# Performance work log

Measured on AMD Instinct MI355X. Metric: run time of the kernel, lower is better.

The kernel has to match this reference:

```python
"""Hybrid decoder block: parallel forgetting-attention (FoX) and sliding-window GQA-with-sinks
branches merged by per-channel sigmoid gates (Griffin-style), followed by a dense SwiGLU FFN.

Inputs:
  x            (BATCH, SEQ, D_MODEL)  residual stream
  norm1_g      (DEPTH, D_MODEL)       pre-mixer RMSNorm gain
  w_in         (DEPTH, D_MODEL, W_IN) single combined input projection (FoX q/k/v/forget, SWA q/k/v, 2 branch gates)
  b_forget     (DEPTH, H_A)           FoX forget-gate bias
  attn_sinks   (DEPTH, H_B)           per-head sink logits of the SWA branch
  rel_bias     (NUM_BUCKETS, H_B)     T5 relative-position bias table, shared by all layers
  w_branch_a   (DEPTH, H_A*DH_A, D_MODEL) FoX branch -> D_MODEL
  w_branch_b   (DEPTH, H_B*DH_B, D_MODEL) SWA branch -> D_MODEL
  w_out        (DEPTH, D_MODEL, D_MODEL)  single output projection of the merged mixer
  norm2_g      (DEPTH, D_MODEL)       pre-FFN RMSNorm gain
  w_ffn_gate, w_ffn_up (DEPTH, D_MODEL, D_FF); w_ffn_down (DEPTH, D_FF, D_MODEL)
  final_g      (D_MODEL,)             final RMSNorm gain
Output: (BATCH, SEQ, D_MODEL)
"""
import jax, jax.numpy as jnp
from jax import lax
import numpy as np

D_MODEL = 4096
BATCH = 4
SEQ = 4096
DEPTH = 1

H_A = 16
DH_A = 128
H_B = 32
HKV_B = 4
G_B = H_B // HKV_B
DH_B = 64
WINDOW = 128
NUM_BUCKETS = 32
MAX_DISTANCE = 128
BLOCK = 128
D_FF = ((8 * D_MODEL // 3 + 255) // 256) * 256
EPS = 1e-6

W_QA = H_A * DH_A
W_KA = H_A * DH_A
W_VA = H_A * DH_A
W_FA = H_A
W_QB = H_B * DH_B
W_KB = HKV_B * DH_B
W_VB = HKV_B * DH_B
W_GA = D_MODEL
W_GB = D_MODEL
W_IN = W_QA + W_KA + W_VA + W_FA + W_QB + W_KB + W_VB + W_GA + W_GB


def rms_norm(x, g):
    xf = x.astype(jnp.float32)
    y = xf * lax.rsqrt(jnp.mean(xf * xf, axis=-1, keepdims=True) + EPS)
    return (y * g.astype(jnp.float32)).astype(x.dtype)


def t5_bucket(dist):
    max_exact = NUM_BUCKETS // 2
    small = dist < max_exact
    large = max_exact + (np.log(np.maximum(dist, 1) / max_exact) / np.log(MAX_DISTANCE / max_exact)
                         * (NUM_BUCKETS - max_exact)).astype(np.int64)
    large = np.minimum(large, NUM_BUCKETS - 1)
    return np.where(small, dist, large)


def band_geometry(n_blocks):
    ql = np.arange(BLOCK)[:, None]
    kl = np.arange(2 * BLOCK)[None, :]
    dist = ql + BLOCK - kl
    in_window = (dist >= 0) & (dist < WINDOW)
    key_global = np.arange(n_blocks)[:, None, None] * BLOCK - BLOCK + kl[None]
    mask = in_window[None] & (key_global >= 0)
    bucket = t5_bucket(np.clip(dist, 0, None))
    return jnp.asarray(mask), jnp.asarray(bucket.astype(np.int32))


def forgetting_attention(q, k, v, f_logit):
    B, S, H, D = q.shape
    n_blocks = S // BLOCK
    log_f = jax.nn.log_sigmoid(f_logit.astype(jnp.float32))
    c = lax.cumsum(log_f, axis=1).transpose(0, 2, 1)
    key_pos = jnp.arange(S)
    scale = D ** -0.5

    def one_block(i):
        start = i * BLOCK
        q_blk = lax.dynamic_slice_in_dim(q, start, BLOCK, axis=1)
        c_q = lax.dynamic_slice_in_dim(c, start, BLOCK, axis=2)
        s = jnp.einsum('bqhd,bkhd->bhqk', q_blk, k, preferred_element_type=jnp.float32) * scale
        s = s + c_q[..., None] - c[:, :, None, :]
        q_pos = start + jnp.arange(BLOCK)
        causal = key_pos[None, :] <= q_pos[:, None]
        p = jax.nn.softmax(jnp.where(causal, s, -jnp.inf), axis=-1)
        return jnp.einsum('bhqk,bkhd->bqhd', p.astype(v.dtype), v)

    out = lax.map(one_block, jnp.arange(n_blocks))
    return out.transpose(1, 0, 2, 3, 4).reshape(B, S, H * D)


def sliding_window_sink_attention(q, k, v, sinks, rel_bias):
    B, S = q.shape[:2]
    n_blocks = S // BLOCK
    mask, bucket = band_geometry(n_blocks)
    bias = rel_bias.astype(jnp.float32)[bucket].transpose(2, 0, 1).reshape(HKV_B, G_B, BLOCK, 2 * BLOCK)
    qb = q.reshape(B, n_blocks, BLOCK, HKV_B, G_B, DH_B)

    def band(t):
        tp = jnp.pad(t, ((0, 0), (BLOCK, 0), (0, 0), (0, 0))).reshape(B, n_blocks + 1, BLOCK, HKV_B, DH_B)
        return jnp.concatenate([tp[:, :-1], tp[:, 1:]], axis=2)

    kb, vb = band(k), band(v)
    s = jnp.einsum('bnqhgd,bnkhd->bnhgqk', qb, kb, preferred_element_type=jnp.float32) * (DH_B ** -0.5)
    s = jnp.where(mask[None, :, None, None], s + bias, -jnp.inf)
    sink = sinks.astype(jnp.float32).reshape(1, 1, HKV_B, G_B, 1, 1)
    m = jnp.maximum(jnp.max(s, axis=-1, keepdims=True), sink)
    p = jnp.exp(s - m)
    p = p / (jnp.sum(p, axis=-1, keepdims=True) + jnp.exp(sink - m))
    o = jnp.einsum('bnhgqk,bnkhd->bnqhgd', p.astype(v.dtype), vb)
    return o.reshape(B, S, H_B * DH_B)


def setup_inputs(seed: int = 0) -> dict:
    key = jax.random.key(seed)
    ks = jax.random.split(key, 16)
    f32 = jnp.float32

    def w(k, shape, fan_in):
        return jax.random.normal(k, shape, f32) * (fan_in ** -0.5)

    return {
        "x": jax.random.normal(ks[0], (BATCH, SEQ, D_MODEL), f32),
        "norm1_g": 1.0 + 0.02 * jax.random.normal(ks[1], (DEPTH, D_MODEL), f32),
        "w_in": w(ks[2], (DEPTH, D_MODEL, W_IN), D_MODEL),
        "b_forget": 0.1 * jax.random.normal(ks[3], (DEPTH, H_A), f32),
        "attn_sinks": 0.5 * jax.random.normal(ks[4], (DEPTH, H_B), f32),
        "rel_bias": 0.1 * jax.random.normal(ks[5], (NUM_BUCKETS, H_B), f32),
        "w_branch_a": w(ks[6], (DEPTH, H_A * DH_A, D_MODEL), H_A * DH_A),
        "w_branch_b": w(ks[7], (DEPTH, H_B * DH_B, D_MODEL), H_B * DH_B),
        "w_out": w(ks[8], (DEPTH, D_MODEL, D_MODEL), D_MODEL),
        "norm2_g": 1.0 + 0.02 * jax.random.normal(ks[9], (DEPTH, D_MODEL), f32),
        "w_ffn_gate": w(ks[10], (DEPTH, D_MODEL, D_FF), D_MODEL),
        "w_ffn_up": w(ks[11], (DEPTH, D_MODEL, D_FF), D_MODEL),
        "w_ffn_down": w(ks[12], (DEPTH, D_FF, D_MODEL), D_FF),
        "final_g": 1.0 + 0.02 * jax.random.normal(ks[13], (D_MODEL,), f32),
    }


def reference(x, norm1_g, w_in, b_forget, attn_sinks, rel_bias, w_branch_a, w_branch_b,
              w_out, norm2_g, w_ffn_gate, w_ffn_up, w_ffn_down, final_g):
    B, S, _ = x.shape
    split_at = list(np.cumsum([W_QA, W_KA, W_VA, W_FA, W_QB, W_KB, W_VB, W_GA])[:])
    for l in range(DEPTH):
        h = rms_norm(x, norm1_g[l])
        proj = jnp.einsum('bsd,dn->bsn', h, w_in[l])
        qa, ka, va, fa, qb, kb, vb, ga, gb = jnp.split(proj, split_at, axis=-1)
        qa = qa.reshape(B, S, H_A, DH_A)
        ka = ka.reshape(B, S, H_A, DH_A)
        va = va.reshape(B, S, H_A, DH_A)
        fa = fa + b_forget[l]
        qb = qb.reshape(B, S, HKV_B, G_B, DH_B)
        kb = kb.reshape(B, S, HKV_B, DH_B)
        vb = vb.reshape(B, S, HKV_B, DH_B)

        ya = jnp.einsum('bsc,cd->bsd', forgetting_attention(qa, ka, va, fa), w_branch_a[l])
        yb = jnp.einsum('bsc,cd->bsd', sliding_window_sink_attention(qb, kb, vb, attn_sinks[l], rel_bias),
                        w_branch_b[l])
        mixed = jax.nn.sigmoid(ga) * ya + jax.nn.sigmoid(gb) * yb
        x = x + jnp.einsum('bsd,de->bse', mixed, w_out[l])

        h = rms_norm(x, norm2_g[l])
        hidden = jax.nn.silu(jnp.einsum('bsd,df->bsf', h, w_ffn_gate[l])) * jnp.einsum('bsd,df->bsf', h, w_ffn_up[l])
        x = x + jnp.einsum('bsf,fd->bsd', hidden, w_ffn_down[l])
    return rms_norm(x, final_g)
```

## Files before the change

kernel.hip:

```cpp
#include <hip/hip_runtime.h>
#include <cstdio>
#include <cstdint>

namespace pg8 {
#define PG8_LAS __attribute__((address_space(3)))
typedef unsigned short bf16_t;
typedef short bf16x8 __attribute__((ext_vector_type(8)));
typedef float f32x4 __attribute__((ext_vector_type(4)));
typedef unsigned u32x4 __attribute__((ext_vector_type(4)));
typedef int i32x4 __attribute__((ext_vector_type(4)));
constexpr int BM = 256, BK = 64, HALF = 128, HTB = HALF * BK * 2  , STAGE_BYTES = 8 * HTB, NXCD = 8, WGM = 8;

__host__ __device__ __forceinline__ int lds_byte(int r, int c) { const int st = (r >> 4) * 2 + (c >> 5), rr = r & 15, cc = c & 31, ob = rr * 64 + cc * 2; return st * 1024 + (ob ^ (((ob >> 9) & 1) << 5)); }
__host__ __device__ __forceinline__ void stage_rc(int b, int& R, int& C) { const int st = b / 1024, sb = b % 1024, swz = sb ^ (((sb >> 9) & 1) << 5); R = (st >> 1) * 16 + swz / 64; C = (st & 1) * 32 + (swz % 64) / 2; }
__host__ __device__ __forceinline__ int perm32(int rho) { const int n = rho >> 4, i = rho & 15; return 8 * (i >> 2) + 4 * n + (i & 3); }

struct Unit { int pm, pn, src; };
struct Gemm { const bf16_t* A; const bf16_t* Bt; int M, N, K; const bf16_t* A2; const bf16_t* Bt2; };

struct StaticOrder {
    int nM, nN, nwg, G, c;
    __host__ __device__ void init(int M, int N, int G_, int c_) { nM = M / BM; nN = N / BM; nwg = nM * nN; G = G_; c = c_; }
    __host__ __device__ bool next(int i, Unit& u) const {
        const long L = (long)i * G + c; if (L >= nwg) return false;
        int wgid = (int)L; { const int q = nwg / NXCD, r = nwg % NXCD, xcd = wgid % NXCD, off = wgid / NXCD; wgid = (xcd < r ? xcd * (q + 1) : r * (q + 1) + (xcd - r) * q) + off; }
        const int nig = WGM * nN, gid = wgid / nig, fm = gid * WGM, gsz = (nM - fm) < WGM ? (nM - fm) : WGM;
        u.pm = fm + ((wgid % nig) % gsz); u.pn = (wgid % nig) / gsz; u.src = 0; return true;
    }
    __device__ __forceinline__ void a_ready(const Unit&) const {}
    __device__ __forceinline__ void done(const Unit&) const {}
};
struct TailOrder : StaticOrder {
    int nfull, c0;
    __host__ __device__ bool next(int i, Unit& u) const {
        long L;
        if (i < nfull) L = (long)i * G + c; else { if (c < c0) return false; L = (long)nfull * G + (long)(i - nfull) * (G - c0) + (c - c0); }
        if (L >= nwg) return false;
        int wgid = (int)L; { const int q = nwg / NXCD, r = nwg % NXCD, xcd = wgid % NXCD, off = wgid / NXCD; wgid = (xcd < r ? xcd * (q + 1) : r * (q + 1) + (xcd - r) * q) + off; }
        const int nig = WGM * nN, gid = wgid / nig, fm = gid * WGM, gsz = (nM - fm) < WGM ? (nM - fm) : WGM;
        u.pm = fm + ((wgid % nig) % gsz); u.pn = (wgid % nig) / gsz; u.src = 0; return true;
    }
};
struct SquareOrder : StaticOrder {
    __host__ __device__ bool next(int i, Unit& u) const {
        if (G != 256 || nM != 64 || nN != 16) return StaticOrder::next(i, u);
        if (i >= 4) return false;
        const int k = c & 7, s = c >> 3; u.pm = 16 * i + 8 * (k & 1) + (s & 7); u.pn = 4 * (k >> 1) + (s >> 3); u.src = 0; return true;
    }
};
#ifndef SQ_ORDER
#define SQ_ORDER SquareOrder
#define SQ_DUAL DualSquare
#endif
struct DualSquare : SquareOrder {
    __host__ __device__ bool next(int i, Unit& u) const { const bool ok = SquareOrder::next(i >> 1, u); u.src = i & 1; return ok; }
};
struct DualOrder : StaticOrder {
    __host__ __device__ bool next(int i, Unit& u) const { const bool ok = StaticOrder::next(i >> 1, u); u.src = i & 1; return ok; }
};

struct HotOrder : StaticOrder {
    __host__ __device__ bool next(int i, Unit& u) const { const bool ok = StaticOrder::next(i, u); u.pm = c & 7; u.pn = 0; return ok; }
};
__device__ __forceinline__ f32x4 mma16(bf16x8 a, bf16x8 b, f32x4 c) { return __builtin_amdgcn_mfma_f32_16x16x32_bf16(a, b, c, 0, 0, 0); }
__device__ __forceinline__ i32x4 mma16(bf16x8 a, bf16x8 b, i32x4 c) { return __builtin_amdgcn_mfma_i32_16x16x64_i8(__builtin_bit_cast(i32x4, a), __builtin_bit_cast(i32x4, b), c, 0, 0, 0); }
typedef float f32x2_t __attribute__((ext_vector_type(2)));
typedef __bf16 bf16x2_t __attribute__((ext_vector_type(2)));
__device__ __forceinline__ unsigned cvt_pk_bf16(float lo, float hi) { const f32x2_t v = {lo, hi}; const bf16x2_t b = __builtin_convertvector(v, bf16x2_t); return __builtin_bit_cast(unsigned, b); }
__device__ __forceinline__ float bf_lo(unsigned w) { return __builtin_bit_cast(float, w << 16); }
__device__ __forceinline__ float bf_hi(unsigned w) { return __builtin_bit_cast(float, w & 0xffff0000u); }
__device__ __forceinline__ float sigmoid_f(float x) { return __builtin_amdgcn_rcpf(1.f + __builtin_amdgcn_exp2f(-1.4426950408889634f * x)); }
__device__ __forceinline__ u32x4 pack8(f32x4 v0, f32x4 v1) { u32x4 w; w.x = cvt_pk_bf16(v0[0], v0[1]); w.y = cvt_pk_bf16(v0[2], v0[3]); w.z = cvt_pk_bf16(v1[0], v1[1]); w.w = cvt_pk_bf16(v1[2], v1[3]); return w; }

constexpr int IN_TILES = 25;
constexpr int INQ_TILES = 42;
struct EpiInProj {
    static constexpr bool PERM = true, AFTER_DRAIN = false, DUAL = false, I8 = false; typedef f32x4 acc_t;
    const float* rstd; bf16_t* q4;   float* lf; const float* bfor; unsigned* nrm;
    __device__ __forceinline__ void operator()(const f32x4 (&acc)[2][2][4][2], const Unit& u, int wr, int wc, int fr, int fq) const {
        const int row0 = u.pm * BM + wr * 64 + fr; const int pn = u.pn;
        float rs[2][4];
        if (pn == 24) {
            if (wc == 0 && fq < 2) {
#pragma unroll
                for (int ai = 0; ai < 2; ++ai)
#pragma unroll
                    for (int m = 0; m < 4; ++m) rs[ai][m] = rstd[row0 + ai * HALF + m * 16];
                const f32x4 b0 = *(const f32x4*)(bfor + 8 * fq), b1 = *(const f32x4*)(bfor + 8 * fq + 4);
#pragma unroll
                for (int ai = 0; ai < 2; ++ai)
#pragma unroll
                    for (int m = 0; m < 4; ++m) { const int row = row0 + ai * HALF + m * 16;
#pragma unroll
                        for (int n = 0; n < 2; ++n) { const f32x4 v = acc[ai][0][m][n] * rs[ai][m]; const f32x4 b = n ? b1 : b0; f32x4 o;
#pragma unroll
                            for (int j = 0; j < 4; ++j) { const float z = v[j] + b[j]; o[j] = fminf(z, 0.f) - log1pf(expf(-fabsf(z))); }
                            *(f32x4*)(lf + (size_t)row * 16 + 8 * fq + 4 * n) = o; } }
            }
            return;
        }
#pragma unroll
        for (int ai = 0; ai < 2; ++ai)
#pragma unroll
            for (int m = 0; m < 4; ++m) rs[ai][m] = rstd[row0 + ai * HALF + m * 16];
        bf16_t* base = q4 + (size_t)(pn >> 3) * ((size_t)16384 * 2048);
        const int col0 = (pn & 7) * BM + wc * 32 + 8 * fq;
        float mxh[2] = {0.f, 0.f};
#pragma unroll
        for (int ai = 0; ai < 2; ++ai)
#pragma unroll
            for (int m = 0; m < 4; ++m) { const int row = row0 + ai * HALF + m * 16; const float r = rs[ai][m]; bf16_t* rowp = base + (size_t)row * 2048 + col0;
#pragma unroll
                for (int bj = 0; bj < 2; ++bj) { const f32x4 v0 = acc[ai][bj][m][0] * r, v1 = acc[ai][bj][m][1] * r; *(u32x4*)(rowp + bj * HALF) = pack8(v0, v1);
                    if (pn < 16) { float ss = (v0[0] * v0[0] + v0[1] * v0[1]) + (v0[2] * v0[2] + v0[3] * v0[3]) + (v1[0] * v1[0] + v1[1] * v1[1]) + (v1[2] * v1[2] + v1[3] * v1[3]);
                        ss += __shfl_xor(ss, 16); ss += __shfl_xor(ss, 32); mxh[bj] = fmaxf(mxh[bj], ss); } } }
        if (pn < 16) {
#pragma unroll
            for (int bj = 0; bj < 2; ++bj) { float v = mxh[bj]; v = fmaxf(v, __shfl_xor(v, 1)); v = fmaxf(v, __shfl_xor(v, 2)); v = fmaxf(v, __shfl_xor(v, 4)); v = fmaxf(v, __shfl_xor(v, 8));
                if (fr == 0 && fq == 0) (void)__hip_atomic_fetch_max(nrm + (((pn >> 3) * 64 + (u.pm >> 4) * 16 + 2 * (pn & 7) + bj) * 4 + wc), __builtin_bit_cast(unsigned, v), __ATOMIC_RELAXED, __HIP_MEMORY_SCOPE_AGENT); }
        }
    }
};
template <size_t OQB, size_t OKB, size_t OVB>
struct EpiGates8 {
    static constexpr bool PERM = true, AFTER_DRAIN = false, DUAL = false, I8 = true; typedef i32x4 acc_t;
    const float* sx; const unsigned* cmax; unsigned char* wsb; bf16_t* gr; bf16_t* gs;
    __device__ __forceinline__ void operator()(const i32x4 (&acc)[2][2][4][2], const Unit& u, int wr, int wc, int fr, int fq) const {
        const int row0 = u.pm * BM + wr * 64 + fr, cl = wc * 32 + 8 * fq; const int pn = u.pn;
        float rs[2][4];
#pragma unroll
        for (int ai = 0; ai < 2; ++ai)
#pragma unroll
            for (int m = 0; m < 4; ++m) rs[ai][m] = sx[row0 + ai * HALF + m * 16];
        f32x4 sc[2][2];
#pragma unroll
        for (int bj = 0; bj < 2; ++bj) { const f32x4* c = (const f32x4*)(cmax + pn * BM + bj * HALF + cl); sc[bj][0] = c[0] * (1.f / 127.f); sc[bj][1] = c[1] * (1.f / 127.f); }
        if (pn >= 10) {
            const int col0 = (pn - 10) * HALF + cl; const float T = 9.094947017729282e-13f;
#pragma unroll
            for (int ai = 0; ai < 2; ++ai)
#pragma unroll
                for (int m = 0; m < 4; ++m) { const size_t off = (size_t)(row0 + ai * HALF + m * 16) * 4096 + col0; const float r = rs[ai][m]; f32x4 r0, r1, s0, s1;
#pragma unroll
                    for (int j = 0; j < 4; ++j) {
                        const float a0 = sigmoid_f((float)acc[ai][0][m][0][j] * (r * sc[0][0][j])), a1 = sigmoid_f((float)acc[ai][0][m][1][j] * (r * sc[0][1][j]));
                        s0[j] = fmaxf(sigmoid_f((float)acc[ai][1][m][0][j] * (r * sc[1][0][j])), T); s1[j] = fmaxf(sigmoid_f((float)acc[ai][1][m][1][j] * (r * sc[1][1][j])), T);
                        r0[j] = a0 * __builtin_amdgcn_rcpf(s0[j]); r1[j] = a1 * __builtin_amdgcn_rcpf(s1[j]); }
                    *(u32x4*)(gr + off) = pack8(r0, r1); *(u32x4*)(gs + off) = pack8(s0, s1);
                    __builtin_amdgcn_sched_barrier(0); }
            return;
        }
        size_t boff = OQB; int ldc = 2048, colt = pn * BM;
        if (pn == 8) boff = OKB; if (pn == 9) boff = OVB; if (pn >= 8) { ldc = 256; colt = 0; }
        bf16_t* base = (bf16_t*)(wsb + boff);
        const int col0 = colt + cl;
#pragma unroll
        for (int ai = 0; ai < 2; ++ai)
#pragma unroll
            for (int m = 0; m < 4; ++m) { const int row = row0 + ai * HALF + m * 16; const float r = rs[ai][m]; bf16_t* rowp = base + (size_t)row * ldc + col0;
#pragma unroll
                for (int bj = 0; bj < 2; ++bj) { f32x4 v0, v1;
#pragma unroll
                    for (int j = 0; j < 4; ++j) { v0[j] = (float)acc[ai][bj][m][0][j] * (r * sc[bj][0][j]); v1[j] = (float)acc[ai][bj][m][1][j] * (r * sc[bj][1][j]); }
                    *(u32x4*)(rowp + bj * HALF) = pack8(v0, v1); } }
    }
};
struct EpiMix {
    static constexpr bool PERM = true, AFTER_DRAIN = false, DUAL = true, I8 = false; typedef f32x4 acc_t;
    const bf16_t* gr; const bf16_t* gs; bf16_t* mixed;
    template <bool FINAL> __device__ __forceinline__ void run(f32x4 (&acc)[2][2][4][2], const Unit& u, int wr, int wc, int fr, int fq) const {
        const int row0 = u.pm * BM + wr * 64 + fr, col0 = u.pn * BM + wc * 32 + 8 * fq; const bf16_t* g = FINAL ? gs : gr;
        u32x4 b[2], bn[2];
        { const size_t off = (size_t)row0 * 4096 + col0; b[0] = *(const u32x4*)(g + off); b[1] = *(const u32x4*)(g + off + HALF); }
#pragma unroll
        for (int it = 0; it < 8; ++it) { const int ai = it >> 2, m = it & 3; const size_t off = (size_t)(row0 + ai * HALF + m * 16) * 4096 + col0;
            if (it + 1 < 8) { const size_t offn = (size_t)(row0 + ((it + 1) >> 2) * HALF + ((it + 1) & 3) * 16) * 4096 + col0; bn[0] = *(const u32x4*)(g + offn); bn[1] = *(const u32x4*)(g + offn + HALF); }
#pragma unroll
            for (int bj = 0; bj < 2; ++bj) { const u32x4 y = b[bj]; f32x4 v0 = acc[ai][bj][m][0], v1 = acc[ai][bj][m][1];
                v0[0] *= bf_lo(y.x); v0[1] *= bf_hi(y.x); v0[2] *= bf_lo(y.y); v0[3] *= bf_hi(y.y); v1[0] *= bf_lo(y.z); v1[1] *= bf_hi(y.z); v1[2] *= bf_lo(y.w); v1[3] *= bf_hi(y.w);
                if (FINAL) *(u32x4*)(mixed + off + bj * HALF) = pack8(v0, v1); else { acc[ai][bj][m][0] = v0; acc[ai][bj][m][1] = v1; } }
            b[0] = bn[0]; b[1] = bn[1]; }
    }
    __device__ __forceinline__ void mid(f32x4 (&acc)[2][2][4][2], const Unit& u, int wr, int wc, int fr, int fq) const { run<false>(acc, u, wr, wc, fr, fq); }
    __device__ __forceinline__ void operator()(f32x4 (&acc)[2][2][4][2], const Unit& u, int wr, int wc, int fr, int fq) const { run<true>(acc, u, wr, wc, fr, fq); }
};
struct EpiOutX1 {
    static constexpr bool PERM = true, AFTER_DRAIN = false, DUAL = false, I8 = false; typedef f32x4 acc_t;
    const bf16_t* res; bf16_t* cp;
    __device__ __forceinline__ void operator()(const f32x4 (&acc)[2][2][4][2], const Unit& u, int wr, int wc, int fr, int fq) const {
        const int row0 = u.pm * BM + wr * 64 + fr, col0 = u.pn * BM + wc * 32 + 8 * fq;
        u32x4 p[2], pn[2];
        { const size_t off = (size_t)row0 * 4096 + col0; p[0] = *(const u32x4*)(res + off); p[1] = *(const u32x4*)(res + off + HALF); }
#pragma unroll
        for (int it = 0; it < 8; ++it) { const int ai = it >> 2, m = it & 3; const size_t off = (size_t)(row0 + ai * HALF + m * 16) * 4096 + col0;
            if (it + 1 < 8) { const size_t offn = (size_t)(row0 + ((it + 1) >> 2) * HALF + ((it + 1) & 3) * 16) * 4096 + col0; pn[0] = *(const u32x4*)(res + offn); pn[1] = *(const u32x4*)(res + offn + HALF); }
#pragma unroll
            for (int bj = 0; bj < 2; ++bj) { const u32x4 q = p[bj]; f32x4 v0 = acc[ai][bj][m][0], v1 = acc[ai][bj][m][1];
                v0[0] += bf_lo(q.x); v0[1] += bf_hi(q.x); v0[2] += bf_lo(q.y); v0[3] += bf_hi(q.y); v1[0] += bf_lo(q.z); v1[1] += bf_hi(q.z); v1[2] += bf_lo(q.w); v1[3] += bf_hi(q.w);
                *(u32x4*)(cp + off + bj * HALF) = pack8(v0, v1); }
            p[0] = pn[0]; p[1] = pn[1]; }
    }
};
struct EpiDownX2 {
    static constexpr bool PERM = true, AFTER_DRAIN = false, DUAL = false, I8 = false; typedef f32x4 acc_t;
    const bf16_t* xb; bf16_t* xo;
    __device__ __forceinline__ void operator()(const f32x4 (&acc)[2][2][4][2], const Unit& u, int wr, int wc, int fr, int fq) const {
        const int row0 = u.pm * BM + wr * 64 + fr, col0 = u.pn * BM + wc * 32 + 8 * fq;
        u32x4 p[2], pn[2];
        { const size_t off = (size_t)row0 * 4096 + col0; p[0] = *(const u32x4*)(xb + off); p[1] = *(const u32x4*)(xb + off + HALF); }
#pragma unroll
        for (int it = 0; it < 8; ++it) { const int ai = it >> 2, m = it & 3; const size_t off = (size_t)(row0 + ai * HALF + m * 16) * 4096 + col0;
            if (it + 1 < 8) { const size_t offn = (size_t)(row0 + ((it + 1) >> 2) * HALF + ((it + 1) & 3) * 16) * 4096 + col0; pn[0] = *(const u32x4*)(xb + offn); pn[1] = *(const u32x4*)(xb + offn + HALF); }
#pragma unroll
            for (int bj = 0; bj < 2; ++bj) { const u32x4 q = p[bj]; f32x4 v0 = acc[ai][bj][m][0], v1 = acc[ai][bj][m][1];
                v0[0] += bf_lo(q.x); v0[1] += bf_hi(q.x); v0[2] += bf_lo(q.y); v0[3] += bf_hi(q.y); v1[0] += bf_lo(q.z); v1[1] += bf_hi(q.z); v1[2] += bf_lo(q.w); v1[3] += bf_hi(q.w);
                *(u32x4*)(xo + off + bj * HALF) = pack8(v0, v1); }
            p[0] = pn[0]; p[1] = pn[1]; }
    }
};
struct EpiSwiGLU {
    static constexpr bool PERM = true, AFTER_DRAIN = false, DUAL = false, I8 = false; typedef f32x4 acc_t;
    const float* rstd; bf16_t* hid; int pn0;
    __device__ __forceinline__ void operator()(const f32x4 (&acc)[2][2][4][2], const Unit& u, int wr, int wc, int fr, int fq) const {
        const int row0 = u.pm * BM + wr * 64 + fr, col0 = (u.pn + pn0) * HALF + wc * 32 + 8 * fq;
        float rs[2][4];
#pragma unroll
        for (int ai = 0; ai < 2; ++ai)
#pragma unroll
            for (int m = 0; m < 4; ++m) rs[ai][m] = rstd[row0 + ai * HALF + m * 16];
#pragma unroll
        for (int ai = 0; ai < 2; ++ai)
#pragma unroll
            for (int m = 0; m < 4; ++m) { const int row = row0 + ai * HALF + m * 16; const float r = rs[ai][m];
                f32x4 h0, h1;
#pragma unroll
                for (int j = 0; j < 4; ++j) { const float g0 = acc[ai][0][m][0][j] * r, g1 = acc[ai][0][m][1][j] * r;
                    h0[j] = g0 * sigmoid_f(g0) * (acc[ai][1][m][0][j] * r); h1[j] = g1 * sigmoid_f(g1) * (acc[ai][1][m][1][j] * r); }
                *(u32x4*)(hid + (size_t)row * 11008 + col0) = pack8(h0, h1); }
    }
};

struct EpiSwiGLU8 {
    static constexpr bool PERM = true, AFTER_DRAIN = false, DUAL = false, I8 = true; typedef i32x4 acc_t;
    const float* sa; const unsigned* cmax; bf16_t* hid;
    __device__ __forceinline__ void operator()(const i32x4 (&acc)[2][2][4][2], const Unit& u, int wr, int wc, int fr, int fq) const {
        const int row0 = u.pm * BM + wr * 64 + fr, cl = wc * 32 + 8 * fq, col0 = u.pn * HALF + cl;
        float rs[2][4];
#pragma unroll
        for (int ai = 0; ai < 2; ++ai)
#pragma unroll
            for (int m = 0; m < 4; ++m) rs[ai][m] = sa[row0 + ai * HALF + m * 16];
        const f32x4* cg = (const f32x4*)(cmax + u.pn * BM + cl); const f32x4* cu = (const f32x4*)(cmax + u.pn * BM + HALF + cl);
        const f32x4 sg0 = cg[0] * (1.f / 127.f), sg1 = cg[1] * (1.f / 127.f), su0 = cu[0] * (1.f / 127.f), su1 = cu[1] * (1.f / 127.f);
#pragma unroll
        for (int ai = 0; ai < 2; ++ai)
#pragma unroll
            for (int m = 0; m < 4; ++m) { const int row = row0 + ai * HALF + m * 16; const float r = rs[ai][m];
                f32x4 h0, h1;
#pragma unroll
                for (int j = 0; j < 4; ++j) { const float g0 = (float)acc[ai][0][m][0][j] * (r * sg0[j]), g1 = (float)acc[ai][0][m][1][j] * (r * sg1[j]);
                    h0[j] = g0 * sigmoid_f(g0) * ((float)acc[ai][1][m][0][j] * (r * su0[j])); h1[j] = g1 * sigmoid_f(g1) * ((float)acc[ai][1][m][1][j] * (r * su1[j])); }
                *(u32x4*)(hid + (size_t)row * 11008 + col0) = pack8(h0, h1); }
    }
};

struct EpiNull8 {
    static constexpr bool PERM = true, AFTER_DRAIN = false, DUAL = false, I8 = true; typedef i32x4 acc_t;
    bf16_t* sink;
    __device__ __forceinline__ void operator()(const i32x4 (&acc)[2][2][4][2], const Unit& u, int wr, int wc, int fr, int fq) const {
        if (sink == nullptr) {
#pragma unroll
            for (int ai = 0; ai < 2; ++ai)
#pragma unroll
                for (int m = 0; m < 4; ++m)
#pragma unroll
                    for (int bj = 0; bj < 2; ++bj) *(i32x4*)((int*)nullptr + (size_t)(ai * 4 + m) * 4096 + bj * HALF + fr * 8 + fq * 1024 + u.pm) = acc[ai][bj][m][0] + acc[ai][bj][m][1]; }
    }
};

struct EpiNull {
    static constexpr bool PERM = true, AFTER_DRAIN = false, DUAL = false, I8 = false; typedef f32x4 acc_t;
    bf16_t* sink;
    __device__ __forceinline__ void operator()(const f32x4 (&acc)[2][2][4][2], const Unit& u, int wr, int wc, int fr, int fq) const {
        if (sink == nullptr) {
#pragma unroll
            for (int ai = 0; ai < 2; ++ai)
#pragma unroll
                for (int m = 0; m < 4; ++m)
#pragma unroll
                    for (int bj = 0; bj < 2; ++bj) *(u32x4*)((bf16_t*)nullptr + (size_t)(ai * 4 + m) * 4096 + bj * HALF + fr * 8 + fq * 1024 + u.pm) = pack8(acc[ai][bj][m][0], acc[ai][bj][m][1]); }
    }
};


template <class Epi, class Sched, bool ALIGN_EPI = false, bool SP2 = false>
__device__ __forceinline__ void gemm_phase(PG8_LAS unsigned char* lds, const Gemm g, const Sched& S, const Epi& E) {
    const int tid = threadIdx.x, wid = __builtin_amdgcn_readfirstlane(tid >> 6), lane = tid & 63, wr = wid >> 2, wc = wid & 3, fr = lane & 15, fq = lane >> 4;
    constexpr bool I8 = Epi::I8;
    typedef typename Epi::acc_t acc_t;
    const int pitchB = g.K * (I8 ? 1 : 2), nt = pitchB / (BK * 2);
    unsigned voffA[2], voffB[2];
#pragma unroll
    for (int i = 0; i < 2; ++i) { int R, C; stage_rc(tid * 16 + i * 8192, R, C); const int Rb = Epi::PERM ? ((R & ~31) + perm32(R & 31)) : R;
        voffA[i] = (unsigned)(R * pitchB + C * 2); voffB[i] = (unsigned)(Rb * pitchB + C * 2); }
    const size_t kstep = (size_t)(BK * 2);
    const size_t hstep = (size_t)HALF * pitchB;
    const size_t tstep = 2 * hstep;
    const unsigned ldsw = (unsigned)wid * 1024u;
    const int aoff = lds_byte(wr * 64 + fr, fq * 8), boff = lds_byte(wc * 32 + fr, fq * 8);
#define PG8_SA(b, h) (((b) * 2 + (h)) * HTB)
#define PG8_SB(b, h) ((4 + (b) * 2 + (h)) * HTB)
#define PG8_STAGE(bufoff, gbase, voff) do { _Pragma("unroll") for (int _i = 0; _i < 2; ++_i) \
        __builtin_amdgcn_global_load_lds((const unsigned*)((const char*)(gbase) + (voff)[_i]), (PG8_LAS unsigned*)(lds + (bufoff) + ldsw + _i * 8192), 16, 0, 0); } while (0)
#define PG8_LDA(dst, b, h) do { _Pragma("unroll") for (int m = 0; m < 4; ++m) _Pragma("unroll") for (int k = 0; k < 2; ++k) dst[m][k] = *(const PG8_LAS bf16x8*)(lds + PG8_SA(b, h) + aoff + m * 2048 + k * 1024); } while (0)
#define PG8_LDB(dst, b, h) do { _Pragma("unroll") for (int n = 0; n < 2; ++n) _Pragma("unroll") for (int k = 0; k < 2; ++k) dst[n][k] = *(const PG8_LAS bf16x8*)(lds + PG8_SB(b, h) + boff + n * 2048 + k * 1024); } while (0)
#define PG8_MMA(ai, bj, At, Bt) do { __builtin_amdgcn_s_setprio(1); _Pragma("unroll") for (int m = 0; m < 4; ++m) _Pragma("unroll") for (int n = 0; n < 2; ++n) _Pragma("unroll") for (int k = 0; k < 2; ++k) \
        acc[ai][bj][m][n] = mma16(Bt[n][k], At[m][k], acc[ai][bj][m][n]); __builtin_amdgcn_s_setprio(0); } while (0)
#define PG8_WAIT_V(n) asm volatile("s_waitcnt vmcnt(" #n ")" ::: "memory")
#define PG8_WAIT_L(n) asm volatile("s_waitcnt lgkmcnt(" #n ")" ::: "memory")
#define PG8_BAR __builtin_amdgcn_s_barrier()
#define PG8_SCHED __builtin_amdgcn_sched_barrier(0)
    Unit cur, nxt; int ui = 0;
    if (!S.next(0, cur)) return;
    acc_t acc[2][2][4][2];
#pragma unroll
    for (int a = 0; a < 2; ++a)
#pragma unroll
        for (int b = 0; b < 2; ++b)
#pragma unroll
            for (int m = 0; m < 4; ++m)
#pragma unroll
                for (int n = 0; n < 2; ++n) acc[a][b][m][n] = acc_t{};
    bf16x8 At[4][2], B0[2][2], B1[2][2];
    const char* cA = (const char*)(cur.src ? g.A2 : g.A) + (size_t)cur.pm * tstep; const char* cB = (const char*)(cur.src ? g.Bt2 : g.Bt) + (size_t)cur.pn * tstep;
    S.a_ready(cur);
    if constexpr (SP2) {
        PG8_STAGE(PG8_SB(0, 0), cB, voffB); PG8_STAGE(PG8_SB(0, 1), cB + hstep, voffB); PG8_STAGE(PG8_SA(0, 0), cA, voffA); PG8_STAGE(PG8_SA(0, 1), cA + hstep, voffA);
        if (wr == 1) PG8_BAR;
        PG8_WAIT_V(2); PG8_BAR;
        PG8_STAGE(PG8_SB(1, 0), cB + kstep, voffB); PG8_STAGE(PG8_SA(1, 0), cA + kstep, voffA); PG8_STAGE(PG8_SB(1, 1), cB + hstep + kstep, voffB);
        PG8_WAIT_V(6); PG8_BAR;
    } else {
        PG8_STAGE(PG8_SB(0, 0), cB, voffB); PG8_STAGE(PG8_SA(0, 0), cA, voffA); PG8_STAGE(PG8_SB(0, 1), cB + hstep, voffB); PG8_STAGE(PG8_SA(0, 1), cA + hstep, voffA);
        if (wr == 1) PG8_BAR;
        PG8_WAIT_V(4); PG8_BAR;
        PG8_STAGE(PG8_SB(1, 0), cB + kstep, voffB); PG8_STAGE(PG8_SA(1, 0), cA + kstep, voffA); PG8_STAGE(PG8_SB(1, 1), cB + hstep + kstep, voffB);
        PG8_WAIT_V(6); PG8_BAR;
    }
    for (;;) {
        const bool has_next = S.next(ui + 1, nxt);
        const char* nA = has_next ? (const char*)(nxt.src ? g.A2 : g.A) + (size_t)nxt.pm * tstep : cA; const char* nB = has_next ? (const char*)(nxt.src ? g.Bt2 : g.Bt) + (size_t)nxt.pn * tstep : cB;
        for (int t = 0; t < nt; t += 2) {
            const bool last = (t == nt - 2);
            const char* a1 = cA + (size_t)(t + 1) * kstep;
            const char* a2 = last ? nA : cA + (size_t)(t + 2) * kstep; const char* b2 = last ? nB : cB + (size_t)(t + 2) * kstep;
            const char* a3 = a2 + kstep; const char* b3 = b2 + kstep;
            if (last && has_next) S.a_ready(nxt);
            if constexpr (SP2) {
            PG8_LDB(B0, 0, 0); PG8_LDB(B1, 0, 1); PG8_SCHED; PG8_LDA(At, 0, 0); PG8_STAGE(PG8_SA(1, 1), a1 + hstep, voffA);
            PG8_WAIT_V(8); PG8_WAIT_L(0); PG8_BAR; PG8_MMA(0, 0, At, B0); PG8_MMA(0, 1, At, B1); PG8_BAR; PG8_SCHED;
            PG8_LDA(At, 0, 1); PG8_STAGE(PG8_SB(0, 0), b2, voffB); PG8_STAGE(PG8_SB(0, 1), b2 + hstep, voffB); PG8_STAGE(PG8_SA(0, 0), a2, voffA);
            PG8_WAIT_V(8); PG8_WAIT_L(0); PG8_BAR; PG8_MMA(1, 0, At, B0); PG8_MMA(1, 1, At, B1); PG8_BAR; PG8_SCHED;
            PG8_LDB(B0, 1, 0); PG8_LDB(B1, 1, 1); PG8_SCHED; PG8_LDA(At, 1, 0); PG8_STAGE(PG8_SA(0, 1), a2 + hstep, voffA);
            PG8_WAIT_V(8); PG8_WAIT_L(0); PG8_BAR; PG8_MMA(0, 0, At, B0); PG8_MMA(0, 1, At, B1); PG8_BAR; PG8_SCHED;
            PG8_LDA(At, 1, 1); PG8_STAGE(PG8_SB(1, 0), b3, voffB); PG8_STAGE(PG8_SB(1, 1), b3 + hstep, voffB); PG8_STAGE(PG8_SA(1, 0), a3, voffA);
            PG8_WAIT_V(8); PG8_WAIT_L(0); PG8_BAR; PG8_MMA(1, 0, At, B0); PG8_MMA(1, 1, At, B1); PG8_BAR; PG8_SCHED;
            } else {
            PG8_LDB(B0, 0, 0); PG8_SCHED; PG8_LDA(At, 0, 0); PG8_STAGE(PG8_SA(1, 1), a1 + hstep, voffA);
            PG8_WAIT_L(8); PG8_BAR; PG8_WAIT_L(0); PG8_MMA(0, 0, At, B0); PG8_BAR; PG8_SCHED;
            PG8_LDB(B1, 0, 1); PG8_STAGE(PG8_SB(0, 0), b2, voffB);
            PG8_BAR; PG8_WAIT_L(0); PG8_MMA(0, 1, At, B1); PG8_BAR;
            PG8_LDA(At, 0, 1); PG8_STAGE(PG8_SA(0, 0), a2, voffA);
            PG8_BAR; PG8_WAIT_L(0); PG8_MMA(1, 0, At, B0); PG8_BAR; PG8_SCHED;
            PG8_STAGE(PG8_SB(0, 1), b2 + hstep, voffB);
            PG8_WAIT_V(6); PG8_BAR; PG8_MMA(1, 1, At, B1); PG8_BAR;
            PG8_LDB(B0, 1, 0); PG8_SCHED; PG8_LDA(At, 1, 0); PG8_STAGE(PG8_SA(0, 1), a2 + hstep, voffA);
            PG8_WAIT_L(8); PG8_BAR; PG8_WAIT_L(0); PG8_MMA(0, 0, At, B0); PG8_BAR; PG8_SCHED;
            PG8_LDB(B1, 1, 1); PG8_STAGE(PG8_SB(1, 0), b3, voffB);
            PG8_BAR; PG8_WAIT_L(0); PG8_MMA(0, 1, At, B1); PG8_BAR;
            PG8_LDA(At, 1, 1); PG8_STAGE(PG8_SA(1, 0), a3, voffA);
            PG8_BAR; PG8_WAIT_L(0); PG8_MMA(1, 0, At, B0); PG8_BAR; PG8_SCHED;
            PG8_STAGE(PG8_SB(1, 1), b3 + hstep, voffB);
            PG8_WAIT_V(6); PG8_BAR; PG8_MMA(1, 1, At, B1); PG8_BAR;
            }
        }
        if constexpr (ALIGN_EPI) { if (wr == 0) PG8_BAR; }
        bool keep_acc = false;
        if constexpr (Epi::DUAL) { if (cur.src == 0) { E.mid(acc, cur, wr, wc, fr, fq); keep_acc = true; } }
        if (!keep_acc) { E(acc, cur, wr, wc, fr, fq); S.done(cur); }
        if (!has_next) break;
        if (!keep_acc) {
#pragma unroll
        for (int a = 0; a < 2; ++a)
#pragma unroll
            for (int b = 0; b < 2; ++b)
#pragma unroll
                for (int m = 0; m < 4; ++m)
#pragma unroll
                    for (int n = 0; n < 2; ++n) acc[a][b][m][n] = acc_t{};
        }
        cur = nxt; cA = nA; cB = nB; ++ui;
        if constexpr (ALIGN_EPI) { if (wr == 1) PG8_BAR; }
    }
    PG8_WAIT_V(0);
    if constexpr (!ALIGN_EPI) { if (wr == 0) PG8_BAR; }
    PG8_BAR;
#undef PG8_SA
#undef PG8_SB
#undef PG8_STAGE
#undef PG8_LDA
#undef PG8_LDB
#undef PG8_MMA
#undef PG8_WAIT_V
#undef PG8_WAIT_L
#undef PG8_BAR
#undef PG8_SCHED
}
}
namespace fox {
using bf16 = unsigned short;
typedef short bf16x8 __attribute__((ext_vector_type(8)));
typedef short s16x4 __attribute__((ext_vector_type(4)));
typedef float f32x16 __attribute__((ext_vector_type(16)));
typedef float f32x4 __attribute__((ext_vector_type(4)));
typedef unsigned u32x4 __attribute__((ext_vector_type(4)));
template <class A, class Bt> struct same_t { static constexpr bool v = false; };
template <class A> struct same_t<A, A> { static constexpr bool v = true; };
constexpr int D = 128, PITCH = 2048;
constexpr float SCALE = 0.08838834764831845f;
constexpr float THR = 8.f;
constexpr bool WSKIP = false;
constexpr int NW = 8, QBLK = 32, KVBLK = 64, QB = NW * QBLK;
constexpr int SHM_V = KVBLK * D * 2, SHM_K = KVBLK * D * 2;
constexpr int LDS_BIAS = 2 * SHM_V + 2 * SHM_K + NW * 64 * 4;
constexpr int LDS_BYTES = LDS_BIAS + 2 * 4096 * 4;
#define KSWZ(row, colB) ((row) * 256 + ((colB) ^ (((row) & 7) << 4)))
#define SBAR() __builtin_amdgcn_sched_barrier(0)
__device__ __forceinline__ int v_st(int k, int c) { const int kk = (k & ~0xC) | ((k & 4) << 1) | ((k & 8) >> 1); return ((kk >> 3) * 4 + (c >> 5)) * 512 + ((kk & 7) * 32 + (c & 31)) * 2; }
__device__ __forceinline__ int v_rd_base(int lane) { return ((lane & 3) << 3) | (((lane >> 2) & 3) << 6) | (((lane >> 4) & 1) << 5) | (((lane >> 5) & 1) << 8); }
constexpr int v_rd_off(int d0, int ks, int half) { return d0 * 512 + ks * 4096 + half * 2048; }
__device__ __forceinline__ int crow(int r, int hi) { return (r & 3) + 8 * (r >> 2) + 4 * hi; }
__device__ __forceinline__ unsigned cvtpk(float lo, float hi) { return pg8::cvt_pk_bf16(lo, hi); }
__device__ __forceinline__ bf16x8 pack8(f32x4 a, f32x4 b) {
    u32x4 w = {cvtpk(a[0], a[1]), cvtpk(a[2], a[3]), cvtpk(b[0], b[1]), cvtpk(b[2], b[3])};
    return *reinterpret_cast<bf16x8*>(&w);
}
template <class T> __device__ __forceinline__ bf16x8 load8(const T* p) {
    if constexpr (same_t<T, float>::v) { return pack8(*(const f32x4*)p, *(const f32x4*)(p + 4)); }
    else { return *reinterpret_cast<const bf16x8*>(p); }
}
__device__ __forceinline__ void mask_tile(f32x16& p0, f32x16& p1, int dq, unsigned W) {
    const float NEG = -__builtin_inff();
#pragma unroll
    for (int r = 0; r < 16; ++r) {
        const int c = (r & 3) + 8 * (r >> 2);
        if ((unsigned)(dq - c) >= W) p0[r] = NEG;
        if ((unsigned)(dq - c - 32) >= W) p1[r] = NEG;
    }
}
__device__ __forceinline__ void partialSM(f32x16& p0, f32x16& p1, float& m_reg, float& mn, float& alpha) {
    float pmax = p0[0]; for (int r = 1; r < 16; ++r) pmax = fmaxf(pmax, p0[r]); for (int r = 0; r < 16; ++r) pmax = fmaxf(pmax, p1[r]);
    { auto rr = __builtin_amdgcn_permlane32_swap(__float_as_uint(pmax), __float_as_uint(pmax), false, false);
      pmax = fmaxf(__uint_as_float(rr[0]), __uint_as_float(rr[1])); }
    constexpr float C2 = 1.4426950408889634f * SCALE;
    if (__builtin_expect(__all((pmax - m_reg) * SCALE <= THR), 1)) { mn = m_reg; alpha = 1.f; }
    else { mn = fmaxf(m_reg, pmax); alpha = __builtin_amdgcn_exp2f((m_reg - mn) * C2); m_reg = mn; }
    const float mnL = -mn * C2;
    for (int r = 0; r < 16; ++r) p0[r] = fmaf(p0[r], C2, mnL); for (int r = 0; r < 16; ++r) p1[r] = fmaf(p1[r], C2, mnL);
    for (int r = 0; r < 16; ++r) p0[r] = __builtin_amdgcn_exp2f(p0[r]);
}
__device__ __forceinline__ void finishSM(f32x16& p0, f32x16& p1, float alpha, float& l_reg, bf16x8& pa0, bf16x8& pa1, bf16x8& pa2, bf16x8& pa3) {
    for (int r = 0; r < 16; ++r) p1[r] = __builtin_amdgcn_exp2f(p1[r]);
    float ps = 0; for (int r = 0; r < 16; ++r) ps += p0[r]; for (int r = 0; r < 16; ++r) ps += p1[r];
    { auto rr = __builtin_amdgcn_permlane32_swap(__float_as_uint(ps), __float_as_uint(ps), false, false);
      ps = __uint_as_float(rr[0]) + __uint_as_float(rr[1]); }
    l_reg = l_reg * alpha + ps;
#define PK4(P, B_, OUT) do { unsigned a0 = cvtpk(P[B_+0], P[B_+1]), a1 = cvtpk(P[B_+2], P[B_+3]);                          \
        unsigned b0 = cvtpk(P[B_+4], P[B_+5]), b1 = cvtpk(P[B_+6], P[B_+7]);                                             \
        auto r0 = __builtin_amdgcn_permlane32_swap(a0, b0, false, false); auto r1 = __builtin_amdgcn_permlane32_swap(a1, b1, false, false); \
        u32x4 w = {r0[0], r1[0], r0[1], r1[1]}; OUT = *reinterpret_cast<bf16x8*>(&w); } while (0)
    PK4(p0, 0, pa0); PK4(p0, 8, pa1); PK4(p1, 0, pa2); PK4(p1, 8, pa3);
#undef PK4
}
template <int KB, bool SK>
__device__ __forceinline__ void qkt(f32x16& p0, f32x16& p1, const char* K_lds, int r32, int hi, const bf16x8* qr, bool act, const char* bias_t) {
    if (SK && !act) { const float NEG = -__builtin_inff();
#pragma unroll
        for (int r = 0; r < 16; ++r) { p0[r] = NEG; p1[r] = NEG; } return; }
#ifdef FOX_NOBIAS
    p0 = f32x16{}; p1 = f32x16{};
#else
#pragma unroll
    for (int g = 0; g < 4; ++g) { const f32x4 b0 = *reinterpret_cast<const f32x4*>(bias_t + g * 32), b1 = *reinterpret_cast<const f32x4*>(bias_t + 128 + g * 32);
        p0[4 * g] = b0[0]; p0[4 * g + 1] = b0[1]; p0[4 * g + 2] = b0[2]; p0[4 * g + 3] = b0[3]; p1[4 * g] = b1[0]; p1[4 * g + 1] = b1[1]; p1[4 * g + 2] = b1[2]; p1[4 * g + 3] = b1[3]; }
#endif
    const char* kb[4];
#pragma unroll
    for (int dd = 0; dd < 4; ++dd) kb[dd] = K_lds + KB * SHM_K + KSWZ(r32, (dd * 16 + hi * 8) * 2);
#pragma unroll
    for (int d0 = 0; d0 < 8; ++d0) { const char* a = kb[d0 & 3] + (d0 >> 2) * 128;
        bf16x8 b0 = *reinterpret_cast<const bf16x8*>(a);
        bf16x8 b1 = *reinterpret_cast<const bf16x8*>(a + 32 * 256);
        p0 = __builtin_amdgcn_mfma_f32_32x32x16_bf16(b0, qr[d0], p0, 0, 0, 0);
        p1 = __builtin_amdgcn_mfma_f32_32x32x16_bf16(b1, qr[d0], p1, 0, 0, 0); }
}
template <int VB, bool SK>
__device__ __forceinline__ void pv_tile(f32x16* o, int vb0, bf16x8 pa0, bf16x8 pa1, bf16x8 pa2, bf16x8 pa3, bool act) {
    if (SK && !act) return;
#define TRRD(dst, off) asm volatile("ds_read_b64_tr_b16 %0, %1 offset:%2" : "=&v"(dst) : "v"(vb0), "i"(off) : "memory")
#define PV_D0(d0) do { s16x4 l0, l1, l2, l3, h0, h1, h2, h3; constexpr int b_ = VB * SHM_V + v_rd_off(d0, 0, 0);     \
        TRRD(l0, b_); TRRD(h0, b_ + 2048); TRRD(l1, b_ + 4096); TRRD(h1, b_ + 6144); TRRD(l2, b_ + 8192); TRRD(h2, b_ + 10240); TRRD(l3, b_ + 12288); TRRD(h3, b_ + 14336); \
        asm volatile("s_waitcnt lgkmcnt(0)" ::: "memory"); SBAR();                 \
        o[d0] = __builtin_amdgcn_mfma_f32_32x32x16_bf16(pa0, (bf16x8){l0[0], l0[1], l0[2], l0[3], h0[0], h0[1], h0[2], h0[3]}, o[d0], 0, 0, 0);   \
        o[d0] = __builtin_amdgcn_mfma_f32_32x32x16_bf16(pa1, (bf16x8){l1[0], l1[1], l1[2], l1[3], h1[0], h1[1], h1[2], h1[3]}, o[d0], 0, 0, 0);   \
        o[d0] = __builtin_amdgcn_mfma_f32_32x32x16_bf16(pa2, (bf16x8){l2[0], l2[1], l2[2], l2[3], h2[0], h2[1], h2[2], h2[3]}, o[d0], 0, 0, 0);   \
        o[d0] = __builtin_amdgcn_mfma_f32_32x32x16_bf16(pa3, (bf16x8){l3[0], l3[1], l3[2], l3[3], h3[0], h3[1], h3[2], h3[3]}, o[d0], 0, 0, 0); } while (0)
    PV_D0(0); PV_D0(1); PV_D0(2); PV_D0(3);
#undef PV_D0
#undef TRRD
}
template <class TIn, class TOut> struct BlockRef { const TIn* Q; const TIn* K; const TIn* V; TOut* O; int P0; int jlo; int boff; };
template <class TIn> struct Seam {
    bf16x8 qr[8];
    bf16x8 st_v0, st_v1, st_k0, st_k1; f32x4 sf0, sf1, sf2, sf3;
    f32x4 tq[16];
};
__device__ __forceinline__ int swa_jlo(int P0, int W) { const int lowk = P0 - W + 1; return lowk > 0 ? lowk / KVBLK : 0; }
#define ROW(p, k0, rr) ((p) + ((size_t)(k0) + ((rr) - sr)) * PITCH + soff)
#define VMW() asm volatile("s_waitcnt vmcnt(0)" ::: "memory")
#define VMWN(n) asm volatile("s_waitcnt vmcnt(%0)" :: "i"(n) : "memory")
#define SLOAD_H(Kp, Vp, k0) do { S.st_v0 = load8<TIn>(ROW(Vp, k0, sr)); S.st_v1 = load8<TIn>(ROW(Vp, k0, 32 + sr));              \
                         S.st_k0 = load8<TIn>(ROW(Kp, k0, sr)); S.st_k1 = load8<TIn>(ROW(Kp, k0, 32 + sr)); } while (0)
#define SWRITE_HK(bf) do { *(bf16x8*)(K_lds + (bf) * SHM_K + kws) = S.st_k0; *(bf16x8*)(K_lds + (bf) * SHM_K + kws + 32 * 256) = S.st_k1; } while (0)
#define SWRITE_HV(bf) do { *(bf16x8*)(V_lds + (bf) * SHM_V + vst0) = S.st_v0; *(bf16x8*)(V_lds + (bf) * SHM_V + vst1) = S.st_v1; } while (0)
#define SWRITE_H(bf) do { SWRITE_HV(bf); SWRITE_HK(bf); } while (0)
#define SLOAD_F(p, k0) do { S.sf0 = *(const f32x4*)ROW(p, k0, sr); S.sf1 = *(const f32x4*)(ROW(p, k0, sr) + 4);                \
                            S.sf2 = *(const f32x4*)ROW(p, k0, 32 + sr); S.sf3 = *(const f32x4*)(ROW(p, k0, 32 + sr) + 4); } while (0)
#define SWRITE_KF(bf) do { *(bf16x8*)(K_lds + (bf) * SHM_K + kws) = pack8(S.sf0, S.sf1); *(bf16x8*)(K_lds + (bf) * SHM_K + kws + 32 * 256) = pack8(S.sf2, S.sf3); } while (0)
#define SWRITE_VF(bf) do { *(bf16x8*)(V_lds + (bf) * SHM_V + vst0) = pack8(S.sf0, S.sf1); *(bf16x8*)(V_lds + (bf) * SHM_V + vst1) = pack8(S.sf2, S.sf3); } while (0)
template <class TIn, class TOut>
__device__ __forceinline__ void causal_swa_prime(const BlockRef<TIn, TOut>& cur, int W, char* lds, Seam<TIn>& S) {
    constexpr bool F32 = same_t<TIn, float>::v;
    const int tid = threadIdx.x, wid = __builtin_amdgcn_readfirstlane(tid >> 6), lane = tid & 63, r32 = lane & 31, hi = lane >> 5;
    const int sr = tid >> 4, sc = (tid & 15) * 8, kws = KSWZ(sr, sc * 2); char* K_lds = lds + 2 * SHM_V; const unsigned soff = (unsigned)(sr * PITCH + sc), qoff = (unsigned)(r32 * PITCH + hi * 8);
    const int kb0 = cur.jlo * KVBLK;
    for (int d0 = 0; d0 < 8; ++d0) S.qr[d0] = load8<TIn>(cur.Q + (size_t)(wid * QBLK) * PITCH + qoff + d0 * 16);
    if constexpr (F32) { SLOAD_F((const float*)cur.K, kb0); VMW(); SWRITE_KF(0); SBAR(); SLOAD_F((const float*)cur.V, kb0); }
    else { SLOAD_H(cur.K, cur.V, kb0); VMW(); SWRITE_HK(0); }
    __syncthreads();
}
template <class TIn, class TOut>
__device__ __forceinline__ void causal_swa_block(const BlockRef<TIn, TOut>& cur, const BlockRef<TIn, TOut>& nxt, int skv, int W, char* lds, Seam<TIn>& S) {
    constexpr bool F32 = same_t<TIn, float>::v;
    const int tid = threadIdx.x, wid = __builtin_amdgcn_readfirstlane(tid >> 6), lane = tid & 63, r32 = lane & 31, hi = lane >> 5;
    const int j_lo = cur.jlo;
    int j_hi = (cur.P0 + QB - 1) / KVBLK + 1; if (j_hi > skv / KVBLK) j_hi = skv / KVBLK;
    const int NT = j_hi - j_lo;
    const int kbn = nxt.jlo * KVBLK;
    const int qlo = cur.P0 + wid * QBLK, qm = qlo + r32 - 4 * hi;
    char* V_lds = lds; char* K_lds = lds + 2 * SHM_V; const char* bias_h = lds + cur.boff + hi * 16;
    float* ws = (float*)(lds + 2 * SHM_V + 2 * SHM_K) + wid * 64; float* li_l = ws, * al_l = ws + 32;
    float m_reg = -1e30f, l_reg = 0; f32x16 o[4] = {};
    const int sr = tid >> 4, sc = (tid & 15) * 8, vst0 = v_st(sr, sc), vst1 = v_st(32 + sr, sc), kws = KSWZ(sr, sc * 2); const unsigned soff = (unsigned)(sr * PITCH + sc), qoff = (unsigned)(r32 * PITCH + hi * 8), ooff = (unsigned)(4 * hi * PITCH + r32);
    const int vb0 = (int)(uintptr_t)V_lds + v_rd_base(lane);
    const TIn* Kh = cur.K; const TIn* Vh = cur.V;
#define RESC(a) do { if (__any((a) < 1.f)) { if (hi == 0) al_l[r32] = (a); asm volatile("s_waitcnt lgkmcnt(0)" ::: "memory");              \
                     for (int d_ = 0; d_ < 4; ++d_) for (int r = 0; r < 16; ++r) o[d_][r] *= al_l[crow(r, hi)]; } } while (0)
#define KBASE(t) ((j_lo + (t)) * KVBLK)
#define BIAS_T(t) (bias_h + KBASE(t) * 4)
#define ACT(t) (KBASE(t) <= qlo + QBLK - 1 && KBASE(t) + KVBLK - 1 >= qlo - W + 1)
#define MASKT(P0_, P1_, t) do { const int kb_ = KBASE(t); if ((!SK || ACT(t)) && (kb_ + KVBLK - 1 > qlo || kb_ <= qlo + QBLK - 1 - W)) mask_tile(P0_, P1_, qm - kb_, (unsigned)W); } while (0)
    constexpr int NQL = F32 ? 16 : 8;
    constexpr bool SK = WSKIP && !F32;
#define SEAM_K0() do { VMWN(NQL); if constexpr (F32) { SWRITE_KF(0); SBAR(); SLOAD_F((const float*)nxt.V, kbn); } else { SWRITE_HK(0); } SBAR(); } while (0)
    f32x16 pA0, pA1, pB0, pB1; float mnA, mnB, alA, alB; bf16x8 pa0, pa1, pa2, pa3;
    if constexpr (F32) { VMW(); SWRITE_VF(0); SBAR(); } else { SWRITE_HV(0); SBAR(); }
    if (NT > 1) { if constexpr (F32) SLOAD_F((const float*)Kh, KBASE(1)); else SLOAD_H(Kh, Vh, KBASE(1)); }
    SBAR(); qkt<0, SK>(pA0, pA1, K_lds, r32, hi, S.qr, ACT(0), BIAS_T(0));
    if constexpr (F32) { if (NT > 1) { VMW(); SWRITE_KF(1); SBAR(); SLOAD_F((const float*)Vh, KBASE(1)); } }
    MASKT(pA0, pA1, 0); partialSM(pA0, pA1, m_reg, mnA, alA);
    if (NT > 1) { VMW(); if constexpr (F32) { SWRITE_VF(1); SBAR(); if (NT > 2) SLOAD_F((const float*)Kh, KBASE(2)); } else SWRITE_H(1); }
    __syncthreads();
#define HALF_STEP(PX0, PX1, mnX, alX, PY0, PY1, alY, t, KB, VB, SB) do {                                                      \
        SBAR(); qkt<KB, SK>(PX0, PX1, K_lds, r32, hi, S.qr, ACT(t), BIAS_T(t));                                             \
        finishSM(PY0, PY1, alY, l_reg, pa0, pa1, pa2, pa3); SBAR();                                                           \
        if ((t) + 1 < NT) { if constexpr (F32) { VMW(); SWRITE_KF(SB); SBAR(); SLOAD_F((const float*)Vh, KBASE((t) + 1)); }  \
                            else { SLOAD_H(Kh, Vh, KBASE((t) + 1)); } SBAR(); }                                               \
        pv_tile<VB, SK>(o, vb0, pa0, pa1, pa2, pa3, ACT((t) - 1)); MASKT(PX0, PX1, (t)); partialSM(PX0, PX1, m_reg, mnX, alX);                                        \
        __syncthreads();                                                                                                      \
        if ((t) + 1 < NT) { VMW(); if constexpr (F32) { SWRITE_VF(SB); SBAR(); if ((t) + 2 < NT) SLOAD_F((const float*)Kh, KBASE((t) + 2)); } \
                            else { SWRITE_H(SB); } }                                                                          \
        RESC(alX); __syncthreads(); } while (0)
    for (int t = 1; t + 1 < NT; t += 2) {
        HALF_STEP(pB0, pB1, mnB, alB, pA0, pA1, alA, t, 1, 0, 0);
        HALF_STEP(pA0, pA1, mnA, alA, pB0, pB1, alB, t + 1, 0, 1, 1);
    }
    const bool even = (NT & 1) == 0;
    if (even) { SBAR(); qkt<1, SK>(pB0, pB1, K_lds, r32, hi, S.qr, ACT(NT - 1), BIAS_T(NT - 1)); SBAR(); }
#define QROW(e) (nxt.Q + (size_t)(wid * QBLK) * PITCH + qoff + ((e) >> 1) * 16 + ((e) & 1) * 4)
    if constexpr (F32) { SLOAD_F((const float*)nxt.K, kbn); SBAR();
#pragma unroll
        for (int e = 0; e < 8; ++e) S.tq[e] = *(const f32x4*)QROW(e); }
    else { SLOAD_H(nxt.K, nxt.V, kbn); SBAR();
#pragma unroll
        for (int d0 = 0; d0 < 8; ++d0) S.qr[d0] = load8<TIn>(nxt.Q + (size_t)(wid * QBLK) * PITCH + qoff + d0 * 16); }
    SBAR();
    finishSM(pA0, pA1, alA, l_reg, pa0, pa1, pa2, pa3); SBAR();
    if constexpr (F32) {
#pragma unroll
        for (int e = 8; e < 16; ++e) S.tq[e] = *(const f32x4*)QROW(e); SBAR(); }
#undef QROW
    pv_tile<0, SK>(o, vb0, pa0, pa1, pa2, pa3, ACT(even ? NT - 2 : NT - 1));
    if (even) { MASKT(pB0, pB1, NT - 1); partialSM(pB0, pB1, m_reg, mnB, alB); __syncthreads(); RESC(alB);
        finishSM(pB0, pB1, alB, l_reg, pa0, pa1, pa2, pa3); SBAR(); pv_tile<1, SK>(o, vb0, pa0, pa1, pa2, pa3, ACT(NT - 1)); }
    SBAR(); SEAM_K0();
    if (hi == 0) li_l[r32] = l_reg; asm volatile("s_waitcnt lgkmcnt(0)" ::: "memory");
    float rli[16];
#pragma unroll
    for (int r = 0; r < 16; ++r) rli[r] = __builtin_amdgcn_rcpf(li_l[crow(r, hi)]);
    TOut* Ow = cur.O + (size_t)(wid * QBLK) * PITCH;
#pragma unroll
    for (int r = 0; r < 16; ++r) { const int orow = (r & 3) + 8 * (r >> 2);
#pragma unroll
        for (int d0 = 0; d0 < 4; ++d0) { const float v = o[d0][r] * rli[r];
            if constexpr (same_t<TOut, float>::v) { Ow[(size_t)orow * PITCH + d0 * 32 + ooff] = v; }
            else { const float vn = __shfl_xor(v, 1);
                   if ((r32 & 1) == 0) *(unsigned*)(Ow + (size_t)orow * PITCH + d0 * 32 + ooff) = cvtpk(v, vn); } } }
    if constexpr (F32) {
#pragma unroll
        for (int d0 = 0; d0 < 8; ++d0) S.qr[d0] = pack8(S.tq[2 * d0], S.tq[2 * d0 + 1]); }
    __syncthreads();
#undef RESC
#undef KBASE
#undef BIAS_T
#undef ACT
#undef MASKT
#undef SEAM_K0
#undef HALF_STEP
}
#undef ROW
#undef VMW
#undef VMWN
#undef SLOAD_H
#undef SWRITE_HK
#undef SWRITE_HV
#undef SWRITE_H
#undef SLOAD_F
#undef SWRITE_KF
#undef SWRITE_VF

}
namespace swa {
using bf16 = unsigned short;
typedef short bf16x8 __attribute__((ext_vector_type(8)));
typedef short s16x4 __attribute__((ext_vector_type(4)));
typedef float f32x16 __attribute__((ext_vector_type(16)));
typedef unsigned u32x4 __attribute__((ext_vector_type(4)));
constexpr int KP = 144, VP = 520;
constexpr int LDS_K = 0, LDS_V = 256 * KP, LDS_TBL = LDS_V + 64 * VP, LDS_BYTES = LDS_TBL + 8 * 192 * 4;
constexpr float LOG2E = 1.4426950408889634f;
struct Tensors { const bf16* Q; const bf16* K; const bf16* V; bf16* O; const float* sinks; const float* relb; };
__device__ __forceinline__ int t5_bucket(int d) {
    if (d < 16) return d;
    return 16 + (d >= 19) + (d >= 21) + (d >= 24) + (d >= 27) + (d >= 31) + (d >= 35) + (d >= 40) + (d >= 46) + (d >= 52) + (d >= 59) + (d >= 67) + (d >= 77) + (d >= 87) + (d >= 99) + (d >= 113);
}
__device__ __forceinline__ unsigned cvtpk(float lo, float hi) { return pg8::cvt_pk_bf16(lo, hi); }

__device__ __forceinline__ void swa_unit(char* lds, const Tensors& T, int b, int kvh, int blk) {
    const int tid = threadIdx.x, wid = __builtin_amdgcn_readfirstlane(tid >> 6), lane = tid & 63, c32 = lane & 31, hi = lane >> 5;
    const int hq = kvh * 8 + wid;
    const float NEG = -__builtin_inff();
    const long tok0 = (long)b * 4096 + 128 * (blk - 1);
#pragma unroll
    for (int i = 0; i < 4; ++i) {
        const int id = tid + 512 * i, key = id >> 3, ch = id & 7;
        bf16x8 kv = {0, 0, 0, 0, 0, 0, 0, 0}, vv = {0, 0, 0, 0, 0, 0, 0, 0};
        if (blk > 0 || key >= 128) { const size_t off = (size_t)(tok0 + key) * 256 + kvh * 64 + ch * 8; kv = *(const bf16x8*)(T.K + off); vv = *(const bf16x8*)(T.V + off); }
        *(bf16x8*)(lds + LDS_K + key * KP + ch * 16) = kv;
#pragma unroll
        for (int j = 0; j < 8; ++j) *(short*)(lds + LDS_V + (ch * 8 + j) * VP + key * 2) = vv[j];
    }
    float* tbl = (float*)(lds + LDS_TBL) + wid * 192;
    for (int j = lane; j < 192; j += 64) { const int dist = j - 32; float v = NEG; if (dist >= 0 && dist < 128) v = T.relb[t5_bucket(dist) * 32 + hq] * LOG2E; tbl[j] = v; }
    const float sink2 = T.sinks[hq] * LOG2E;
    __syncthreads();
    const float* tb = tbl + (c32 - 4 * hi + 160);
    for (int a = 0; a < 4; ++a) {
        const size_t qrow = (size_t)b * 4096 + blk * 128 + a * 32 + c32;
        bf16x8 qf[4];
#pragma unroll
        for (int ks = 0; ks < 4; ++ks) qf[ks] = *(const bf16x8*)(T.Q + qrow * 2048 + hq * 64 + ks * 16 + hi * 8);
        f32x16 S[5];
#pragma unroll
        for (int t = 0; t < 5; ++t) {
            S[t] = f32x16{};
            const char* kp = lds + LDS_K + (32 * (a + t) + c32) * KP + hi * 16;
#pragma unroll
            for (int ks = 0; ks < 4; ++ks) { const bf16x8 kf = *(const bf16x8*)(kp + ks * 32); S[t] = __builtin_amdgcn_mfma_f32_32x32x16_bf16(kf, qf[ks], S[t], 0, 0, 0); }
        }
        float mx = sink2;
#pragma unroll
        for (int t = 0; t < 5; ++t) {
            const bool dead = (blk == 0) && (a + t < 4);
#pragma unroll
            for (int r = 0; r < 16; ++r) {
                float s = fmaf(S[t][r], 0.125f * LOG2E, tb[-((r & 3) + 8 * (r >> 2)) - 32 * t]);
                if (dead) s = NEG;
                S[t][r] = s; mx = fmaxf(mx, s);
            }
        }
        mx = fmaxf(mx, __shfl_xor(mx, 32));
        float sum = 0.f;
#pragma unroll
        for (int t = 0; t < 5; ++t)
#pragma unroll
            for (int r = 0; r < 16; ++r) { const float p = __builtin_amdgcn_exp2f(S[t][r] - mx); S[t][r] = p; sum += p; }
        sum += __shfl_xor(sum, 32);
        const float inv = 1.f / (sum + __builtin_amdgcn_exp2f(sink2 - mx));
        f32x16 O0 = f32x16{}, O1 = f32x16{};
#pragma unroll
        for (int t = 0; t < 5; ++t)
#pragma unroll
            for (int s = 0; s < 2; ++s) {
                u32x4 aw; aw.x = cvtpk(S[t][8 * s] * inv, S[t][8 * s + 1] * inv); aw.y = cvtpk(S[t][8 * s + 2] * inv, S[t][8 * s + 3] * inv);
                aw.z = cvtpk(S[t][8 * s + 4] * inv, S[t][8 * s + 5] * inv); aw.w = cvtpk(S[t][8 * s + 6] * inv, S[t][8 * s + 7] * inv);
                const bf16x8 af = __builtin_bit_cast(bf16x8, aw);
                const char* vp = lds + LDS_V + c32 * VP + (32 * (a + t) + 16 * s + 4 * hi) * 2;
                const s16x4 l0 = *(const s16x4*)(vp), h0 = *(const s16x4*)(vp + 16), l1 = *(const s16x4*)(vp + 32 * VP), h1 = *(const s16x4*)(vp + 32 * VP + 16);
                O0 = __builtin_amdgcn_mfma_f32_32x32x16_bf16(af, (bf16x8){l0[0], l0[1], l0[2], l0[3], h0[0], h0[1], h0[2], h0[3]}, O0, 0, 0, 0);
                O1 = __builtin_amdgcn_mfma_f32_32x32x16_bf16(af, (bf16x8){l1[0], l1[1], l1[2], l1[3], h1[0], h1[1], h1[2], h1[3]}, O1, 0, 0, 0);
            }
        bf16* Ob = T.O + ((size_t)b * 4096 + blk * 128 + a * 32) * 2048 + hq * 64;
#pragma unroll
        for (int r = 0; r < 16; ++r) { const int q = (r & 3) + 8 * (r >> 2) + 4 * hi;
            const float v0 = O0[r], v1 = O1[r]; const float n0 = __shfl_xor(v0, 1), n1 = __shfl_xor(v1, 1);
            if ((c32 & 1) == 0) { *(unsigned*)(Ob + (size_t)q * 2048 + c32) = cvtpk(v0, n0); *(unsigned*)(Ob + (size_t)q * 2048 + 32 + c32) = cvtpk(v1, n1); } }
    }
    __syncthreads();
}
}

constexpr int NWAVES = 8;
#ifndef FFN_I8
#define FFN_I8 1
#endif
#ifndef PG_ALIGN
#define PG_ALIGN true
#endif
#ifndef PG_SP2
#define PG_SP2 true
#endif
#ifndef PROBE8_SKIP_BF16
#define PROBE8_SKIP_BF16 0
#endif
#ifndef FFN_I8_TILES
#define FFN_I8_TILES 78
#endif
#ifndef MK_N_LAUNCHES
#define MK_N_LAUNCHES 1
#endif
constexpr int PER_PHASE = 11;
constexpr int N_LAUNCHES = MK_N_LAUNCHES;
static_assert(N_LAUNCHES == 1 || N_LAUNCHES == PER_PHASE, "MK_N_LAUNCHES is 1 or 11");

constexpr int BATCH = 4, SEQ = 4096, DM = 4096, M = BATCH * SEQ;
constexpr int H_A = 16, H_B = 32, HKV_B = 4;
constexpr int W_IN = 16912, D_FF = 11008;
constexpr int N_IN = pg8::IN_TILES * 256;
constexpr int N_INQ = pg8::INQ_TILES * 256;
constexpr int N_WIN = N_IN + N_INQ;
constexpr float EPS = 1e-6f;

constexpr size_t MiB = 1u << 20;
constexpr size_t WS_CTL = 0, CTL_ZERO_BYTES = 512 * 1024;
constexpr size_t WS_RSTD1 = 1 * MiB;
constexpr size_t WS_SX = 1 * MiB + 256 * 1024;
constexpr size_t WS_SA = 1 * MiB + 512 * 1024;
constexpr size_t WS_WIN = 2 * MiB;
constexpr size_t WS_WA = 136 * MiB, WS_WB = 152 * MiB, WS_WO = 168 * MiB;
constexpr size_t WS_Q4 = 200 * MiB;
constexpr size_t WS_KB = 456 * MiB, WS_VB = 464 * MiB;
constexpr size_t WS_LF = 472 * MiB, WS_CC = 473 * MiB;
constexpr size_t WS_SGA = 474 * MiB, WS_SGB = 602 * MiB;
constexpr size_t WS_WGU = 730 * MiB;
constexpr size_t WS_WD = 902 * MiB;
constexpr size_t WS_WGQ = 988 * MiB;
constexpr size_t WS_END = 1074 * MiB;
constexpr size_t WS_MIXED = WS_WIN;
constexpr size_t WS_X1B = WS_Q4;
constexpr size_t WS_HID = WS_Q4 + 128 * MiB;
static_assert(WS_WIN + (size_t)N_WIN * DM * 2 <= WS_WA && WS_HID + (size_t)M * D_FF * 2 <= WS_WGU && WS_WGU + (size_t)2 * D_FF * DM * 2 <= WS_WD && WS_WD + (size_t)DM * D_FF * 2 <= WS_WGQ && WS_WGQ + (size_t)2 * D_FF * DM <= WS_END, "d_ws map");
constexpr size_t DO_XB = 0, DO_OA = 128 * MiB, DO_OB = 192 * MiB;
constexpr size_t DO_XQ = 128 * MiB, DO_WINQ = 192 * MiB;
constexpr size_t DO_X1Q = 128 * MiB;
constexpr int CW_BAR = 4096;
constexpr int CW_RSQ2 = 16384, CW_RSQ3 = 32768;
constexpr int CW_NORM = 49152;
constexpr int CW_CMAX = 65536;
constexpr int CW_AMAX = 98304;
constexpr int CW_CMAXG = 114688;
static_assert(CW_CMAX + 2 * D_FF <= CW_AMAX && CW_AMAX + M <= CW_CMAXG && (CW_CMAXG + N_INQ) * 4 <= (int)CTL_ZERO_BYTES, "CTL words inside the memset region");

constexpr int RING_OFF = 0, RING_BYTES = 133120;
constexpr int MISC_OFF = 135168;
constexpr int LDS_BYTES = 147456;
static_assert(MISC_OFF + 128 <= LDS_BYTES && fox::LDS_BYTES <= RING_BYTES && swa::LDS_BYTES <= RING_BYTES && pg8::STAGE_BYTES <= RING_BYTES, "LDS map");

#define GAS __attribute__((address_space(1)))
#define LAS __attribute__((address_space(3)))
typedef unsigned short bf16;
typedef unsigned v4u __attribute__((ext_vector_type(4)));
typedef float f32x4 __attribute__((ext_vector_type(4)));
typedef GAS unsigned gu32;
#define RLX_AGENT __ATOMIC_RELAXED, __HIP_MEMORY_SCOPE_AGENT
#define LDS_WAIT() asm volatile("s_waitcnt lgkmcnt(0)" ::: "memory")
#define VM_WAIT() asm volatile("s_waitcnt vmcnt(0)" ::: "memory")

#define XB_TMO      128
#define XB_XCNT(j)  (256  + 64 * (j))
#define XB_XSUB(j)  (1280 + 64 * (j))
#define XB_XGEN(j)  (2304 + 64 * (j))
#define XB_TOP      3328
#define XB_TOPGEN   3392
#define XCD_BAR_WORDS 3456
#define XB_SPIN_CAP (1u << 18)

__device__ __forceinline__ unsigned xb_ld(unsigned* p)              { return __hip_atomic_load(p, __ATOMIC_RELAXED, __HIP_MEMORY_SCOPE_AGENT); }
__device__ __forceinline__ unsigned xb_add(unsigned* p, unsigned v) { return __hip_atomic_fetch_add(p, v, __ATOMIC_RELAXED, __HIP_MEMORY_SCOPE_AGENT); }
__device__ __forceinline__ unsigned xb_xcc_id() { return (unsigned)__builtin_amdgcn_s_getreg((3 << 11) | 20) & 0xFu; }
#define XB_SPIN(cond, bar) do { unsigned _sp = 0; while (cond) { __builtin_amdgcn_s_sleep(1); \
    if ((++_sp & 255u) == 0u) { if (xb_ld(&(bar)[XB_TMO])) break; if (_sp > XB_SPIN_CAP) { atomicAdd(&(bar)[XB_TMO], 1u); break; } } } } while (0)

struct XcdBarrier {
    unsigned* bar; unsigned x;
    volatile LAS unsigned* st;
};
__device__ __forceinline__ XcdBarrier xcd_barrier_post(unsigned* bar, volatile LAS unsigned* st) {
    XcdBarrier b; b.bar = bar; b.x = xb_xcc_id(); b.st = st;
    if (threadIdx.x == 0) (void)xb_add(&bar[XB_XCNT(b.x)], 1u);
    return b;
}
__device__ __forceinline__ void xcd_barrier_complete(unsigned* bar, unsigned x, unsigned& nloc, unsigned& nx) {
    const unsigned G = gridDim.x * gridDim.y * gridDim.z;
    unsigned sum, cnt, mine, sp = 0u;
    for (;;) {
        sum = 0u; cnt = 0u; mine = 0u;
#pragma unroll
        for (unsigned j = 0; j < 16; ++j) { const unsigned c = xb_ld(&bar[XB_XCNT(j)]); sum += c; cnt += (c > 0u) ? 1u : 0u; mine = (j == x) ? c : mine; }
        if (sum == G) break;
        __builtin_amdgcn_s_sleep(1);
        if ((++sp & 255u) == 0u) { if (xb_ld(&bar[XB_TMO])) break; if (sp > XB_SPIN_CAP) { atomicAdd(&bar[XB_TMO], 1u); break; } }
    }
    nloc = mine > 0u ? mine : 1u; nx = cnt > 0u ? cnt : 1u;
}
__device__ __forceinline__ void xcd_barrier(const XcdBarrier& b) {
    asm volatile("s_waitcnt vmcnt(0)" ::: "memory");
    __syncthreads();
    if (threadIdx.x == 0) {
        unsigned* bar = b.bar;
        __builtin_amdgcn_s_waitcnt(0);
        unsigned nloc = b.st[0], nx = b.st[1];
        if (nloc == 0u) { xcd_barrier_complete(bar, b.x, nloc, nx); b.st[0] = nloc; b.st[1] = nx; }
        const unsigned old = xb_add(&bar[XB_XSUB(b.x)], 1u);
        const unsigned gen = old / nloc;
        if (old + 1u == (gen + 1u) * nloc) {
            __builtin_amdgcn_fence(__ATOMIC_RELEASE, "agent");
            asm volatile("s_waitcnt vmcnt(0)" ::: "memory");
            const unsigned og = xb_add(&bar[XB_TOP], 1u);
            const unsigned tg = og / nx;
            if (og + 1u == (tg + 1u) * nx) xb_add(&bar[XB_TOPGEN], 1u);
            else XB_SPIN(xb_ld(&bar[XB_TOPGEN]) == tg, bar);
            __builtin_amdgcn_fence(__ATOMIC_ACQUIRE, "agent");
            xb_add(&bar[XB_XGEN(b.x)], 1u);
            asm volatile("s_waitcnt vmcnt(0)" ::: "memory");
        } else {
            XB_SPIN(xb_ld(&bar[XB_XGEN(b.x)]) == gen, bar);
            __builtin_amdgcn_fence(__ATOMIC_ACQUIRE, "agent");
            asm volatile("s_waitcnt vmcnt(0)" ::: "memory");
        }
    }
    __syncthreads();
}

__device__ __forceinline__ unsigned f2bf(float f) { unsigned u = __builtin_bit_cast(unsigned, f); return (u + 0x7fffu + ((u >> 16) & 1u)) >> 16; }
__device__ __forceinline__ unsigned pk2(float lo, float hi) { return f2bf(lo) | (f2bf(hi) << 16); }
__device__ __forceinline__ float wave_sum(float v) {
#pragma unroll
    for (int o = 1; o < 64; o <<= 1) v += __shfl_xor(v, o);
    return v;
}
#ifndef P0_NT
#define P0_NT 1
#endif
#if P0_NT
#define P0_LD(p) __builtin_nontemporal_load(p)
#else
#define P0_LD(p) (*(p))
#endif
__device__ __forceinline__ void p0_item(const float* W, int ldw, int srccol, int nvalid, const float* g, bf16* WT, int K, int dstrow, int k0, LAS float* scr, int lane, unsigned* cmax = nullptr, int wr0 = -1, int wc0 = 0) {
    const int rk = lane >> 4, c4 = (lane & 15) * 4;
    f32x4 v[16];
    if (wr0 >= 0) {
#pragma unroll
        for (int i = 0; i < 16; ++i) v[i] = *(const GAS f32x4*)(W + (size_t)(wr0 + i) * ldw + wc0 + 4 * lane);
    } else if (c4 < nvalid) {
#pragma unroll
        for (int i = 0; i < 16; ++i) v[i] = P0_LD((const GAS f32x4*)(W + (size_t)(k0 + 4 * i + rk) * ldw + srccol + c4));
    } else {
#pragma unroll
        for (int i = 0; i < 16; ++i) v[i] = (f32x4){0.f, 0.f, 0.f, 0.f};
    }
    if (g) {
#pragma unroll
        for (int i = 0; i < 16; ++i) v[i] = v[i] * g[k0 + 4 * i + rk];
    }
    if (cmax) {
        f32x4 mx = {0.f, 0.f, 0.f, 0.f};
#pragma unroll
        for (int i = 0; i < 16; ++i) { mx[0] = fmaxf(mx[0], fabsf(v[i][0])); mx[1] = fmaxf(mx[1], fabsf(v[i][1])); mx[2] = fmaxf(mx[2], fabsf(v[i][2])); mx[3] = fmaxf(mx[3], fabsf(v[i][3])); }
#pragma unroll
        for (int e = 0; e < 4; ++e) { mx[e] = fmaxf(mx[e], __shfl_xor(mx[e], 16)); mx[e] = fmaxf(mx[e], __shfl_xor(mx[e], 32)); }
        if (lane < 16) {
#pragma unroll
            for (int e = 0; e < 4; ++e) (void)__hip_atomic_fetch_max(cmax + dstrow + c4 + e, __builtin_bit_cast(unsigned, mx[e]), __ATOMIC_RELAXED, __HIP_MEMORY_SCOPE_AGENT); }
    }
#pragma unroll
    for (int i = 0; i < 16; ++i) { LAS float* s = scr + (4 * i + rk) * 65 + c4; s[0] = v[i][0]; s[1] = v[i][1]; s[2] = v[i][2]; s[3] = v[i][3]; }
    LDS_WAIT(); asm volatile("" ::: "memory");
    const int nl = lane & 7, kc = lane >> 3;
#pragma unroll
    for (int j = 0; j < 8; ++j) { const int n = nl + 8 * j; const LAS float* s = scr + (8 * kc) * 65 + n;
        v4u o; o.x = pk2(s[0 * 65], s[1 * 65]); o.y = pk2(s[2 * 65], s[3 * 65]); o.z = pk2(s[4 * 65], s[5 * 65]); o.w = pk2(s[6 * 65], s[7 * 65]);
#ifdef PROBE_NOWR
        if (wr0 != -2 || (o.x == 0x12345678u && j == 7))
#endif
        *(GAS v4u*)(WT + (size_t)(dstrow + n) * K + k0 + 8 * kc) = o; }
    LDS_WAIT(); asm volatile("" ::: "memory");
}

__device__ __forceinline__ unsigned q4(float a, float b, float c, float d, float sc) {
    const int ia = (int)fminf(fmaxf(__builtin_rintf(a * sc), -127.f), 127.f), ib = (int)fminf(fmaxf(__builtin_rintf(b * sc), -127.f), 127.f);
    const int ic = (int)fminf(fmaxf(__builtin_rintf(c * sc), -127.f), 127.f), id = (int)fminf(fmaxf(__builtin_rintf(d * sc), -127.f), 127.f);
    return (unsigned)(ia & 255) | ((unsigned)(ib & 255) << 8) | ((unsigned)(ic & 255) << 16) | ((unsigned)(id & 255) << 24);
}
__device__ __forceinline__ v4u q16(v4u p0, v4u p1, float sc) {
    v4u o; o.x = q4(pg8::bf_lo(p0.x), pg8::bf_hi(p0.x), pg8::bf_lo(p0.y), pg8::bf_hi(p0.y), sc); o.y = q4(pg8::bf_lo(p0.z), pg8::bf_hi(p0.z), pg8::bf_lo(p0.w), pg8::bf_hi(p0.w), sc);
    o.z = q4(pg8::bf_lo(p1.x), pg8::bf_hi(p1.x), pg8::bf_lo(p1.y), pg8::bf_hi(p1.y), sc); o.w = q4(pg8::bf_lo(p1.z), pg8::bf_hi(p1.z), pg8::bf_lo(p1.w), pg8::bf_hi(p1.w), sc); return o;
}
struct Args { const float* in[14]; float* out; unsigned char* ws; int ph_lo, ph_hi, li, pad; };

__global__ void __launch_bounds__(NWAVES * 64, 2) hybrid_fwd(Args args) {
    extern __shared__ __attribute__((aligned(16))) unsigned char lds[];
    LAS unsigned char* const L = (LAS unsigned char*)lds;
    volatile LAS unsigned* const MISC = (volatile LAS unsigned*)(L + MISC_OFF);
    const int tid = threadIdx.x, lane = tid & 63, wave = __builtin_amdgcn_readfirstlane(tid >> 6);
    const int G = gridDim.x; const int bx = blockIdx.x; const int vcu = (G % 8 == 0) ? (bx % 8) * (G / 8) + bx / 8 : bx;
    unsigned char* const ws = args.ws;
    gu32* const ctl = (gu32*)(ws + WS_CTL);
    for (int u = tid; u < (LDS_BYTES - MISC_OFF) / 4; u += NWAVES * 64) ((LAS unsigned*)(L + MISC_OFF))[u] = 0u;
    __syncthreads();
    XcdBarrier bar; bar.bar = (unsigned*)(ctl + CW_BAR); bar.x = 0; bar.st = nullptr;
    if (N_LAUNCHES != PER_PHASE) bar = xcd_barrier_post((unsigned*)(ctl + CW_BAR), MISC + 8);
#define GRID_BAR() do { if (N_LAUNCHES != PER_PHASE) xcd_barrier(bar); } while (0)
    const int lo = args.ph_lo, hi = args.ph_hi;
#ifndef PH_MASK
#define PH_MASK 0x7ff
#endif
#define IN(k) ((((PH_MASK) >> (k)) & 1) && lo <= (k) && (k) < hi)
#define BOTH(k) (IN(k) && IN((k) + 1))
    const int gw = vcu * NWAVES + wave, NGW = G * NWAVES;

    const float* x = args.in[0]; float* out = args.out;
#ifdef PROBE_DUP
    const bool dummy = args.pad != 0;
#else
    constexpr bool dummy = false;
#endif
    float* rstd1 = (float*)(ws + WS_RSTD1);
    float* rsq2 = (float*)(ws + WS_CTL) + CW_RSQ2; float* rsq3 = (float*)(ws + WS_CTL) + CW_RSQ3;
    bf16* WIN = (bf16*)(ws + WS_WIN); bf16* WA = (bf16*)(ws + WS_WA); bf16* WB = (bf16*)(ws + WS_WB); bf16* WO = (bf16*)(ws + WS_WO);
    bf16* WGU = (bf16*)(ws + WS_WGU); bf16* WD = (bf16*)(ws + WS_WD);
    bf16* Q4 = (bf16*)(ws + WS_Q4); bf16* KBt = (bf16*)(ws + WS_KB); bf16* VBt = (bf16*)(ws + WS_VB);
    float* LF = (float*)(ws + WS_LF); float* CC = (float*)(ws + WS_CC);
    bf16* SGA = (bf16*)(ws + WS_SGA); bf16* SGB = (bf16*)(ws + WS_SGB);
    bf16* MIXED = (bf16*)(ws + WS_MIXED); bf16* X1B = (bf16*)(ws + WS_X1B); bf16* HID = (bf16*)(ws + WS_HID);
    signed char* WGQ = (signed char*)(ws + WS_WGQ); signed char* XQ = (signed char*)out + DO_XQ; signed char* WINQ = (signed char*)out + DO_WINQ; float* SX = (float*)(ws + WS_SX); float* RSTD2 = (float*)(ws + WS_SX + 65536); signed char* X1Q = (signed char*)out + DO_X1Q; float* SA = (float*)(ws + WS_SA);
    bf16* XB = (bf16*)((unsigned char*)out + DO_XB); bf16* OA = (bf16*)((unsigned char*)out + DO_OA); bf16* OB = (bf16*)((unsigned char*)out + DO_OB);

    if (IN(0)) {
        LAS float* scr = (LAS float*)(L + RING_OFF + wave * 16640);
        const float* g1 = args.in[1]; const float* g2 = args.in[9];
        constexpr int I_IN = 64 * 96, I_FA = 64 * 4, I_GT = 64 * 168, I_A = 32 * 64, I_O = 64 * 64, I_G = 64 * 172, I_D = 172 * 64;
        constexpr int NITEMS = I_IN + I_FA + I_GT + 2 * I_A + I_O + 2 * I_G + I_D, P0_SHIFT = I_IN + I_FA + I_GT;
#ifdef PROBE_P0
#define PCM(x) (args.pad ? nullptr : (x))
#define PWT(x) (args.pad ? HID : (x))
#else
#define PCM(x) (x)
#define PWT(x) (x)
#endif
#ifdef PROBE_WIDE
#define WIDE_ARGS(NB, C0) , (args.pad ? 16 * (r / ((NB) / 4)) : -1), (C0) + 256 * (r % ((NB) / 4))
#elif defined(PROBE_NOWR)
#define WIDE_ARGS(NB, C0) , (args.pad ? -2 : -1), 0
#else
#define WIDE_ARGS(NB, C0)
#endif
        for (int it = gw; it < NITEMS; it += NGW) {
            int r = it + P0_SHIFT; if (r >= NITEMS) r -= NITEMS;

            if (r < I_IN) { const int kb = r / 96, nb = r % 96, n0 = 64 * nb; p0_item(args.in[2], W_IN, n0, 64, g1, PWT(WIN), DM, n0, 64 * kb, scr, lane, nullptr WIDE_ARGS(96, 0)); continue; } r -= I_IN;
            if (r < I_FA) { const int kb = r / 4, nb = r % 4; p0_item(args.in[2], W_IN, 6144, nb == 0 ? 16 : 0, g1, PWT(WIN), DM, 6144 + 64 * nb, 64 * kb, scr, lane); continue; } r -= I_FA;
            if (r < I_GT) { const int kb = r / 168, nb = r % 168, n0 = 64 * nb;
                int d0 = n0; if (n0 >= 2560) { const int c = n0 - 2560, isb = c >= 4096, cc = c - 4096 * isb; d0 = 2560 + 256 * (cc >> 7) + 128 * isb + (cc & 127); }
                p0_item(args.in[2], W_IN, 6160 + n0, 64, g1, PWT(WIN), DM, N_IN + d0, 64 * kb, scr, lane, PCM((unsigned*)(ctl + CW_CMAXG) - N_IN) WIDE_ARGS(168, 6160)); continue; } r -= I_GT;
            if (r < I_A) { const int kb = r / 64, nb = r % 64; p0_item(args.in[6], DM, 64 * nb, 64, nullptr, PWT(WA), 2048, 64 * nb, 64 * kb, scr, lane, nullptr WIDE_ARGS(64, 0)); continue; } r -= I_A;
            if (r < I_A) { const int kb = r / 64, nb = r % 64; p0_item(args.in[7], DM, 64 * nb, 64, nullptr, PWT(WB), 2048, 64 * nb, 64 * kb, scr, lane, nullptr WIDE_ARGS(64, 0)); continue; } r -= I_A;
            if (r < I_O) { const int kb = r / 64, nb = r % 64; p0_item(args.in[8], DM, 64 * nb, 64, nullptr, PWT(WO), DM, 64 * nb, 64 * kb, scr, lane, nullptr WIDE_ARGS(64, 0)); continue; } r -= I_O;
            if (r < I_G) { const int kb = r / 172, nb = r % 172, n0 = 64 * nb; p0_item(args.in[10], D_FF, n0, 64, g2, PWT(WGU), DM, 256 * (n0 >> 7) + (n0 & 127), 64 * kb, scr, lane, PCM((unsigned*)(ctl + CW_CMAX)) WIDE_ARGS(172, 0)); continue; } r -= I_G;
            if (r < I_G) { const int kb = r / 172, nb = r % 172, n0 = 64 * nb; p0_item(args.in[11], D_FF, n0, 64, g2, PWT(WGU), DM, 256 * (n0 >> 7) + 128 + (n0 & 127), 64 * kb, scr, lane, PCM((unsigned*)(ctl + CW_CMAX)) WIDE_ARGS(172, 0)); continue; } r -= I_G;
            { const int kb = r / 64, nb = r % 64; p0_item(args.in[12], DM, 64 * nb, 64, nullptr, PWT(WD), D_FF, 64 * nb, 64 * kb, scr, lane, nullptr WIDE_ARGS(64, 0)); }
        }
        for (int m = gw; m < M; m += NGW) {
            const GAS f32x4* xr = (const GAS f32x4*)(x + (size_t)m * DM) + lane;
            f32x4 v[16]; float s = 0.f;
#pragma unroll
            for (int j = 0; j < 16; ++j) { v[j] = P0_LD(xr + 64 * j); s += (v[j].x * v[j].x + v[j].y * v[j].y) + (v[j].z * v[j].z + v[j].w * v[j].w); }
            s = wave_sum(s);
            float amx = 0.f;
#pragma unroll
            for (int j = 0; j < 16; ++j) amx = fmaxf(amx, fmaxf(fmaxf(fabsf(v[j].x), fabsf(v[j].y)), fmaxf(fabsf(v[j].z), fabsf(v[j].w))));
#pragma unroll
            for (int o = 1; o < 64; o <<= 1) amx = fmaxf(amx, __shfl_xor(amx, o));
            const float rs1 = 1.f / sqrtf(s * (1.f / DM) + EPS), qs = amx > 0.f ? 127.f / amx : 0.f;
            if (lane == 0) { rstd1[m] = rs1; SX[m] = rs1 * amx * (1.f / 127.f); }
            GAS unsigned* q4p = (GAS unsigned*)(XQ + (size_t)m * DM) + lane;
#pragma unroll
            for (int j = 0; j < 16; ++j) q4p[64 * j] = q4(v[j].x, v[j].y, v[j].z, v[j].w, qs);
            GAS unsigned long long* o8 = (GAS unsigned long long*)(XB + (size_t)m * DM) + lane;
#pragma unroll
            for (int j = 0; j < 16; ++j) o8[64 * j] = (unsigned long long)pk2(v[j].x, v[j].y) | ((unsigned long long)pk2(v[j].z, v[j].w) << 32);
        }
        if (BOTH(0)) GRID_BAR();
    }

    if (IN(1)) {
        {   const unsigned* cm = (const unsigned*)(ctl + CW_CMAXG);
            v4u p[8];
            if (gw < N_INQ) { const GAS v4u* src = (const GAS v4u*)(WIN + (size_t)(N_IN + gw) * DM) + 2 * lane;
#pragma unroll
                for (int j = 0; j < 4; ++j) { p[2 * j] = src[128 * j]; p[2 * j + 1] = src[128 * j + 1]; } }
            for (int n = gw; n < N_INQ; n += NGW) {
                v4u pn[8];
                if (n + NGW < N_INQ) { const GAS v4u* src = (const GAS v4u*)(WIN + (size_t)(N_IN + n + NGW) * DM) + 2 * lane;
#pragma unroll
                    for (int j = 0; j < 4; ++j) { pn[2 * j] = src[128 * j]; pn[2 * j + 1] = src[128 * j + 1]; } }
                const float mxv = __builtin_bit_cast(float, __hip_atomic_load(cm + n, RLX_AGENT)); const float sc = mxv > 0.f ? 127.f / mxv : 0.f;
                GAS v4u* dst = (GAS v4u*)(WINQ + (size_t)n * DM) + lane;
#pragma unroll
                for (int j = 0; j < 4; ++j) dst[64 * j] = q16(p[2 * j], p[2 * j + 1], sc);
#pragma unroll
                for (int j = 0; j < 8; ++j) p[j] = pn[j];
            }
        }
        if (BOTH(1)) GRID_BAR();
    }

    if (IN(2)) {
        { pg8::Gemm g{XB, WIN, M, N_IN, DM, nullptr, nullptr}; pg8::StaticOrder S; S.init(M, N_IN, G, bx);
          pg8::EpiInProj E{rstd1, Q4, LF, args.in[3], (unsigned*)(ctl + CW_NORM)};
          pg8::gemm_phase<pg8::EpiInProj, pg8::StaticOrder, PG_ALIGN, PG_SP2>(L + RING_OFF, g, S, E); }
        VM_WAIT(); __syncthreads();
        { pg8::Gemm g{(const bf16*)XQ, (const bf16*)WINQ, M, N_INQ, DM, nullptr, nullptr};
          pg8::TailOrder S; S.init(M, N_INQ, G, bx); S.nfull = (G == 256) ? 9 : (1 << 30); S.c0 = 64;
          typedef pg8::EpiGates8<WS_Q4 + (size_t)3 * M * 2048 * 2, WS_KB, WS_VB> EpiG;
          EpiG E{SX, (const unsigned*)(ctl + CW_CMAXG), ws, SGA, SGB};
          pg8::gemm_phase<EpiG, pg8::TailOrder, PG_ALIGN, PG_SP2>(L + RING_OFF, g, S, E); }
        if (BOTH(2)) GRID_BAR();
    }


    if (IN(4)) {
#ifndef NO_FOX
        {
            using namespace fox;
            constexpr int NX = 8, TOTAL = NX * BATCH * H_A;
            char* fl = (char*)lds + RING_OFF;
            const bf16* Qa = Q4; const bf16* Ka = Q4 + (size_t)M * 2048; const bf16* Va = Q4 + (size_t)2 * M * 2048;
            int Lc = vcu;
            if (Lc < TOTAL) {
                const int W = 1 << 20;
                constexpr float RS = 11.313708498984761f;
                float* wtot = (float*)(fl + 2 * SHM_V + 2 * SHM_K);
#define FOX_TABLE(slot_, L_) do { if ((L_) < TOTAL) { int tq_ = tid; asm volatile("" : "+v"(tq_));     \
                    const int bh_ = (L_) / NX, x_ = (L_) % NX, nk_ = (16 - x_) * QB, s0_ = 8 * tq_; float* tb_ = (float*)(fl + LDS_BIAS + (slot_) * 16384); \
                    float v_[8]; const float* lp_ = LF + ((size_t)(bh_ >> 4) * SEQ + s0_) * 16 + (bh_ & 15); \
                    _Pragma("unroll") for (int i_ = 0; i_ < 8; ++i_) v_[i_] = (s0_ < nk_) ? lp_[(size_t)i_ * 16] : 0.f; \
                    _Pragma("unroll") for (int i_ = 1; i_ < 8; ++i_) v_[i_] += v_[i_ - 1]; \
                    float incl_ = v_[7]; _Pragma("unroll") for (int o_ = 1; o_ < 64; o_ <<= 1) { const float t_ = __shfl_up(incl_, o_); if (lane >= o_) incl_ += t_; } \
                    if (lane == 63) wtot[wave] = incl_; __syncthreads(); \
                    float off_ = incl_ - v_[7]; for (int w_ = 0; w_ < wave; ++w_) off_ += wtot[w_]; \
                    if (s0_ < nk_) { _Pragma("unroll") for (int i_ = 0; i_ < 8; ++i_) tb_[s0_ + i_] = off_ + v_[i_]; } __syncthreads(); \
                    const float cref_ = tb_[x_ * QB]; __syncthreads(); \
                    if (s0_ < nk_) { _Pragma("unroll") for (int i_ = 0; i_ < 8; ++i_) tb_[s0_ + i_] = (cref_ - tb_[s0_ + i_]) * RS; } __syncthreads(); } } while (0)
#define FOX_NSUM(t_, bh_) (__builtin_bit_cast(float, __hip_atomic_load((unsigned*)(ctl + CW_NORM) + ((t_) * 64 + (bh_)) * 4 + 0, RLX_AGENT)) + __builtin_bit_cast(float, __hip_atomic_load((unsigned*)(ctl + CW_NORM) + ((t_) * 64 + (bh_)) * 4 + 1, RLX_AGENT)) + \
                           __builtin_bit_cast(float, __hip_atomic_load((unsigned*)(ctl + CW_NORM) + ((t_) * 64 + (bh_)) * 4 + 2, RLX_AGENT)) + __builtin_bit_cast(float, __hip_atomic_load((unsigned*)(ctl + CW_NORM) + ((t_) * 64 + (bh_)) * 4 + 3, RLX_AGENT)))
#define FOX_U2(bh_) (2.02f * SCALE * sqrtf(FOX_NSUM(0, bh_) * FOX_NSUM(1, bh_)))
#define FOX_JLO(slot_, qb_, u2_) ([&]() { const float* tb_ = (const float*)(fl + LDS_BIAS + (slot_) * 16384); const int p0_ = (qb_) * QB, nd_ = p0_ / KVBLK; const float bq_ = tb_[p0_]; bool keep_ = true; \
                if (lane < nd_) keep_ = ((tb_[KVBLK * lane + KVBLK - 1] - bq_) * (1.f / RS) + (u2_) > -104.f); return (int)__builtin_amdgcn_readfirstlane((int)__builtin_ctzll(__ballot(keep_))); }())
#define FOX_REF(bh_, qb_, slot_) BlockRef<bf16, bf16>{ Qa + ((size_t)((bh_) >> 4) * SEQ + (size_t)(qb_) * QB) * PITCH + ((bh_) & 15) * D, Ka + ((size_t)((bh_) >> 4) * SEQ) * PITCH + ((bh_) & 15) * D, \
                                               Va + ((size_t)((bh_) >> 4) * SEQ) * PITCH + ((bh_) & 15) * D, OA + ((size_t)((bh_) >> 4) * SEQ + (size_t)(qb_) * QB) * PITCH + ((bh_) & 15) * D, (qb_) * QB, \
                                               FOX_JLO(slot_, qb_, FOX_U2(bh_)), LDS_BIAS + (slot_) * 16384 }
                int bh = Lc / NX, xx = Lc % NX, pass = 0, slot = 0;
                FOX_TABLE(0, Lc); FOX_TABLE(1, Lc + G);
                BlockRef<bf16, bf16> cur = FOX_REF(bh, xx, 0);
                Seam<bf16> S;
                causal_swa_prime<bf16, bf16>(cur, W, fl, S);
                for (;;) {
                    const bool more_pass = pass == 0, more_item = Lc + G < TOTAL, last = !more_pass && !more_item;
                    int bhn = bh, xxn = xx, passn = pass + 1, Ln = Lc, slotn = slot;
                    if (!more_pass) { passn = 0; Ln = more_item ? Lc + G : Lc; bhn = Ln / NX; xxn = Ln % NX; slotn = slot ^ 1; }
                    const int qbn = passn ? 15 - xxn : xxn;
                    const BlockRef<bf16, bf16> nxt = last ? cur : FOX_REF(bhn, qbn, slotn);
                    causal_swa_block<bf16, bf16>(cur, nxt, SEQ, W, fl, S);
                    if (last) break;
                    if (passn == 0) FOX_TABLE(slot, Lc + 2 * G);
                    cur = nxt; bh = bhn; xx = xxn; pass = passn; Lc = Ln; slot = slotn;
                }
#undef FOX_REF
#undef FOX_TABLE
#undef FOX_NSUM
#undef FOX_JLO
#undef FOX_U2
            }
        }
#endif
        VM_WAIT(); __syncthreads();
#ifndef NO_SWA
        if (!dummy) {
            const swa::Tensors T{Q4 + (size_t)3 * M * 2048, KBt, VBt, OB, args.in[4], args.in[5]};
#ifdef PROBE_SWA_REP
#ifdef PROBE_SWA_MODE
            for (int u_ = vcu; u_ < BATCH * HKV_B * 32 * (PROBE_SWA_REP - 1); u_ += G) { const int u = u_ & 511; swa::swa_unit<PROBE_SWA_MODE>((char*)lds + RING_OFF, T, u >> 7, (u >> 5) & 3, u & 31); }
            for (int u = vcu; u < BATCH * HKV_B * 32; u += G) swa::swa_unit((char*)lds + RING_OFF, T, u >> 7, (u >> 5) & 3, u & 31);
#else
            for (int u_ = vcu; u_ < BATCH * HKV_B * 32 * PROBE_SWA_REP; u_ += G) { const int u = u_ & 511; swa::swa_unit((char*)lds + RING_OFF, T, u >> 7, (u >> 5) & 3, u & 31); }
#endif
#else
            for (int u = vcu; u < BATCH * HKV_B * 32; u += G) swa::swa_unit((char*)lds + RING_OFF, T, u >> 7, (u >> 5) & 3, u & 31);
#endif
        }
#endif
        if (BOTH(4)) GRID_BAR();
    }

    if (IN(5)) {
        pg8::Gemm g{OA, WA, M, DM, 2048, OB, WB}; pg8::SQ_DUAL S; S.init(M, DM, G, bx); pg8::EpiMix E{SGA, SGB, MIXED};
        pg8::gemm_phase<pg8::EpiMix, pg8::SQ_DUAL, PG_ALIGN, PG_SP2>(L + RING_OFF, g, S, E);
        if (BOTH(5)) GRID_BAR();
    }

    if (IN(6)) {
#if defined(PROBE_DUP) && defined(PROBE_P5_NULL)
        if (dummy) { pg8::Gemm g{MIXED, WO, M, DM, DM, nullptr, nullptr}; pg8::EpiNull E{HID};
#if defined(PROBE_P5_HOT)
            pg8::HotOrder S; S.init(M, DM, G, bx); pg8::gemm_phase<pg8::EpiNull, pg8::HotOrder, PG_ALIGN, PG_SP2>(L + RING_OFF, g, S, E);
#else
            pg8::StaticOrder S; S.init(M, DM, G, bx); pg8::gemm_phase<pg8::EpiNull, pg8::StaticOrder, PG_ALIGN, PG_SP2>(L + RING_OFF, g, S, E);
#endif
        } else {
#endif
        pg8::Gemm g{MIXED, WO, M, DM, DM, nullptr, nullptr}; pg8::SQ_ORDER S; S.init(M, DM, G, bx); pg8::EpiOutX1 E{XB, dummy ? HID : X1B};
        pg8::gemm_phase<pg8::EpiOutX1, pg8::SQ_ORDER, PG_ALIGN, PG_SP2>(L + RING_OFF, g, S, E);
#if defined(PROBE_DUP) && defined(PROBE_P5_NULL)
        }
#endif
        if (BOTH(6)) GRID_BAR();
    }

    if (IN(7)) {
#if defined(PROBE_DUP) && defined(PROBE_MFMA_CLOCK)
        if (dummy) {
            typedef short b8 __attribute__((ext_vector_type(8)));
            b8 a = {(short)(0x3f80 + lane), 0x3f80, 0x3f81, 0x3f82, 0x3f83, 0x3f84, 0x3f85, 0x3f86}, b = {0x3f80, (short)(0x3f80 + wave), 0x3f81, 0x3f82, 0x3f83, 0x3f84, 0x3f85, 0x3f86};
            f32x4 c[16];
#pragma unroll
            for (int i = 0; i < 16; ++i) c[i] = (f32x4){0.f, 0.f, 0.f, 0.f};
            for (int it = 0; it < PROBE_MFMA_CLOCK; ++it) {
#pragma unroll
                for (int i = 0; i < 16; ++i) c[i] = __builtin_amdgcn_mfma_f32_16x16x32_bf16(a, b, c[i], 0, 0, 0);
            }
            f32x4 s = c[0];
#pragma unroll
            for (int i = 1; i < 16; ++i) s = s + c[i];
            if (s[0] == 12345.678f) ((float*)HID)[tid] = s[1] + s[2] + s[3];
        } else
#endif
        {
            v4u p[8];
            if (gw < M) { const GAS v4u* src = (const GAS v4u*)(X1B + (size_t)gw * DM) + 2 * lane;
#pragma unroll
                for (int j = 0; j < 4; ++j) { p[2 * j] = src[128 * j]; p[2 * j + 1] = src[128 * j + 1]; } }
            for (int m = gw; m < M; m += NGW) {
                v4u pn[8];
                if (m + NGW < M) { const GAS v4u* src = (const GAS v4u*)(X1B + (size_t)(m + NGW) * DM) + 2 * lane;
#pragma unroll
                    for (int j = 0; j < 4; ++j) { pn[2 * j] = src[128 * j]; pn[2 * j + 1] = src[128 * j + 1]; } }
                float s = 0.f, amx = 0.f;
#pragma unroll
                for (int j = 0; j < 8; ++j) {
#pragma unroll
                    for (int e = 0; e < 4; ++e) { const float a = pg8::bf_lo(p[j][e]), b = pg8::bf_hi(p[j][e]); s += a * a + b * b; amx = fmaxf(amx, fmaxf(fabsf(a), fabsf(b))); } }
                s = wave_sum(s);
#pragma unroll
                for (int o = 1; o < 64; o <<= 1) amx = fmaxf(amx, __shfl_xor(amx, o));
                const float rs2 = 1.f / sqrtf(s * (1.f / DM) + EPS), sc = amx > 0.f ? 127.f / amx : 0.f;
                if (lane == 0) { RSTD2[m] = rs2; SA[m] = rs2 * amx * (1.f / 127.f); }
                GAS v4u* dst = (GAS v4u*)(X1Q + (size_t)m * DM) + lane;
#pragma unroll
                for (int j = 0; j < 4; ++j) dst[64 * j] = q16(p[2 * j], p[2 * j + 1], sc);
#pragma unroll
                for (int j = 0; j < 8; ++j) p[j] = pn[j];
            }
        }
        {
            const unsigned* cm = (const unsigned*)(ctl + CW_CMAX);
            constexpr int NQ = FFN_I8 ? FFN_I8_TILES * 256 : 0;
            v4u p[8];
            if (gw < NQ) { const GAS v4u* src = (const GAS v4u*)(WGU + (size_t)gw * DM) + 2 * lane;
#pragma unroll
                for (int j = 0; j < 4; ++j) { p[2 * j] = src[128 * j]; p[2 * j + 1] = src[128 * j + 1]; } }
            for (int n = gw; n < NQ; n += NGW) {
                v4u pn[8];
                if (n + NGW < NQ) { const GAS v4u* src = (const GAS v4u*)(WGU + (size_t)(n + NGW) * DM) + 2 * lane;
#pragma unroll
                    for (int j = 0; j < 4; ++j) { pn[2 * j] = src[128 * j]; pn[2 * j + 1] = src[128 * j + 1]; } }
                const float mxv = __builtin_bit_cast(float, __hip_atomic_load(cm + n, RLX_AGENT)); const float sc = mxv > 0.f ? 127.f / mxv : 0.f;
                GAS v4u* dst = (GAS v4u*)(WGQ + (size_t)n * DM) + lane;
#pragma unroll
                for (int j = 0; j < 4; ++j) dst[64 * j] = q16(p[2 * j], p[2 * j + 1], sc);
#pragma unroll
                for (int j = 0; j < 8; ++j) p[j] = pn[j];
            }
        }
        if (BOTH(7)) GRID_BAR();
    }

    if (IN(8)) {
#if FFN_I8
        {
            pg8::Gemm g8{(const bf16*)X1Q, (const bf16*)WGQ, M, FFN_I8_TILES * 256, DM, nullptr, nullptr}; pg8::StaticOrder S; S.init(M, FFN_I8_TILES * 256, G, bx);
#if defined(PROBE_DUP) && defined(PROBE_NULL8)
            if (dummy) { pg8::EpiNull8 E{HID}; pg8::gemm_phase<pg8::EpiNull8, pg8::StaticOrder, PG_ALIGN, PG_SP2>(L + RING_OFF, g8, S, E); } else
#endif
            { pg8::EpiSwiGLU8 E{SA, (const unsigned*)(ctl + CW_CMAX), HID};
            pg8::gemm_phase<pg8::EpiSwiGLU8, pg8::StaticOrder, PG_ALIGN, PG_SP2>(L + RING_OFF, g8, S, E); } }
        if (FFN_I8_TILES < 86 && !(PROBE8_SKIP_BF16 && dummy)) {
            VM_WAIT(); __syncthreads();
            pg8::Gemm g{X1B, WGU + (size_t)FFN_I8_TILES * 256 * DM, M, (86 - FFN_I8_TILES) * 256, DM, nullptr, nullptr}; pg8::StaticOrder S; S.init(M, (86 - FFN_I8_TILES) * 256, G, bx);
            pg8::EpiSwiGLU E{RSTD2, HID, FFN_I8_TILES};
            pg8::gemm_phase<pg8::EpiSwiGLU, pg8::StaticOrder, PG_ALIGN, PG_SP2>(L + RING_OFF, g, S, E); }
#else
        { pg8::Gemm g{X1B, WGU, M, 2 * D_FF, DM, nullptr, nullptr}; pg8::StaticOrder S; S.init(M, 2 * D_FF, G, bx); pg8::EpiSwiGLU E{RSTD2, HID, 0};
          pg8::gemm_phase<pg8::EpiSwiGLU, pg8::StaticOrder, PG_ALIGN, PG_SP2>(L + RING_OFF, g, S, E); }
#endif
        if (BOTH(8)) GRID_BAR();
    }

    if (IN(9)) {
#if defined(PROBE_DUP) && defined(PROBE_P8_HOT)
        if (dummy) { pg8::Gemm g{HID, WD, M, DM, D_FF, nullptr, nullptr}; pg8::HotOrder S; S.init(M, DM, G, bx); pg8::EpiDownX2 E{X1B, MIXED};
            pg8::gemm_phase<pg8::EpiDownX2, pg8::HotOrder, PG_ALIGN, PG_SP2>(L + RING_OFF, g, S, E); } else
#endif
        { pg8::Gemm g{HID, WD, M, DM, D_FF, nullptr, nullptr}; pg8::SQ_ORDER S; S.init(M, DM, G, bx); pg8::EpiDownX2 E{X1B, dummy ? MIXED : X1B};
        pg8::gemm_phase<pg8::EpiDownX2, pg8::SQ_ORDER, PG_ALIGN, PG_SP2>(L + RING_OFF, g, S, E); }
        if (BOTH(9)) GRID_BAR();
    }

    if (IN(10)) {
        const float* fg = args.in[13];
        for (int m = gw; m < M; m += 2 * NGW) {
            const GAS v4u* xr0 = (const GAS v4u*)(X1B + (size_t)m * DM) + lane; const GAS v4u* xr1 = xr0 + (size_t)NGW * (DM / 8);
            float* ob = dummy ? (float*)HID : out;
            GAS f32x4* or0 = (GAS f32x4*)(ob + (size_t)m * DM) + 2 * lane; GAS f32x4* or1 = or0 + (size_t)NGW * (DM / 4); const GAS f32x4* gr = (const GAS f32x4*)fg + 2 * lane;
            v4u p[8], q[8]; float s0 = 0.f, s1 = 0.f;
#pragma unroll
            for (int j = 0; j < 8; ++j) { p[j] = xr0[64 * j]; q[j] = xr1[64 * j]; }
#pragma unroll
            for (int j = 0; j < 8; ++j) {
#pragma unroll
                for (int e = 0; e < 4; ++e) { const float a = pg8::bf_lo(p[j][e]), b = pg8::bf_hi(p[j][e]), c = pg8::bf_lo(q[j][e]), d = pg8::bf_hi(q[j][e]); s0 += a * a + b * b; s1 += c * c + d * d; } }
            s0 = wave_sum(s0); s1 = wave_sum(s1);
            const float rs0 = 1.f / sqrtf(s0 * (1.f / DM) + EPS), rs1 = 1.f / sqrtf(s1 * (1.f / DM) + EPS);
#pragma unroll
            for (int j = 0; j < 8; ++j) { const f32x4 g0 = gr[128 * j], g1 = gr[128 * j + 1];
                const f32x4 a0 = {pg8::bf_lo(p[j].x), pg8::bf_hi(p[j].x), pg8::bf_lo(p[j].y), pg8::bf_hi(p[j].y)}, a1 = {pg8::bf_lo(p[j].z), pg8::bf_hi(p[j].z), pg8::bf_lo(p[j].w), pg8::bf_hi(p[j].w)};
                const f32x4 b0 = {pg8::bf_lo(q[j].x), pg8::bf_hi(q[j].x), pg8::bf_lo(q[j].y), pg8::bf_hi(q[j].y)}, b1 = {pg8::bf_lo(q[j].z), pg8::bf_hi(q[j].z), pg8::bf_lo(q[j].w), pg8::bf_hi(q[j].w)};
                or0[128 * j] = a0 * rs0 * g0; or0[128 * j + 1] = a1 * rs0 * g1; or1[128 * j] = b0 * rs1 * g0; or1[128 * j + 1] = b1 * rs1 * g1; }
        }
    }
#undef IN
#undef BOTH
#undef GRID_BAR
}

extern "C" void kernel_launch(void* const* d_in, const int* in_sizes, int n_in, void* d_out, int out_size, void* d_ws, size_t ws_size, hipStream_t stream) {
    static int grid = 0;
    if (grid == 0) {
        if (n_in != 14 || in_sizes[0] != M * DM || out_size != M * DM || ws_size < WS_END) {
            fprintf(stderr, "kernel_launch: built for 14 inputs, x/out of %d floats, >= %zu bytes of workspace; got n_in %d, in0 %d, out %d, ws %zu; nothing launched\n", M * DM, (size_t)WS_END, n_in, n_in > 0 ? in_sizes[0] : -1, out_size, ws_size);
            grid = -1; return; }
        int dev = 0, cus = 0, per_cu = 0;
        if (hipGetDevice(&dev) != hipSuccess || hipDeviceGetAttribute(&cus, hipDeviceAttributeMultiprocessorCount, dev) != hipSuccess) { fprintf(stderr, "kernel_launch: device query failed\n"); grid = -1; return; }
        if (hipFuncSetAttribute((const void*)hybrid_fwd, hipFuncAttributeMaxDynamicSharedMemorySize, LDS_BYTES) != hipSuccess) { fprintf(stderr, "kernel_launch: hipFuncSetAttribute failed\n"); grid = -1; return; }
        if (hipOccupancyMaxActiveBlocksPerMultiprocessor(&per_cu, (const void*)hybrid_fwd, NWAVES * 64, LDS_BYTES) != hipSuccess || per_cu < 1)
            fprintf(stderr, "kernel_launch: note: occupancy query reports %d workgroups per CU\n", per_cu);
        (void)hipGetLastError();
        grid = cus;
    }
    if (grid < 0) return;
    if (hipMemsetAsync((char*)d_ws + WS_CTL, 0, CTL_ZERO_BYTES, stream) != hipSuccess) { fprintf(stderr, "kernel_launch: hipMemsetAsync failed\n"); return; }
    Args a{};
    for (int i = 0; i < 14; ++i) a.in[i] = (const float*)d_in[i];
    a.out = (float*)d_out; a.ws = (unsigned char*)d_ws;
    for (int li = 0; li < N_LAUNCHES; ++li) {
        a.ph_lo = (N_LAUNCHES == PER_PHASE) ? li : 0; a.ph_hi = (N_LAUNCHES == PER_PHASE) ? li + 1 : PER_PHASE; a.li = li; a.pad = 0;
#ifdef PROBE_DUP
        if (N_LAUNCHES == PER_PHASE && ((PROBE_DUP >> li) & 1)) { a.pad = 1; hipLaunchKernelGGL(hybrid_fwd, dim3(grid), dim3(NWAVES * 64), LDS_BYTES, stream, a); a.pad = 0; }
#endif
        hipLaunchKernelGGL(hybrid_fwd, dim3(grid), dim3(NWAVES * 64), LDS_BYTES, stream, a);
        const hipError_t le = hipPeekAtLastError();
        if (le != hipSuccess) { fprintf(stderr, "kernel_launch: launch %d failed: %s\n", li, hipGetErrorName(le)); break; }
    }
}
```

Before: 5.344 ms.

## Defer weight prep into later phases, quantize gates to u8, enable window skip

```diff
diff --git a/kernel.hip b/kernel.hip
--- a/kernel.hip
+++ b/kernel.hip
@@ -55,6 +55,12 @@
 struct DualSquare : SquareOrder {
     __host__ __device__ bool next(int i, Unit& u) const { const bool ok = SquareOrder::next(i >> 1, u); u.src = i & 1; return ok; }
 };
+template <class Base> struct RangeOrder {
+    Base b; int i0, i1;
+    __host__ __device__ bool next(int i, Unit& u) const { if (i0 + i >= i1) return false; return b.next(i0 + i, u); }
+    __device__ __forceinline__ void a_ready(const Unit&) const {}
+    __device__ __forceinline__ void done(const Unit&) const {}
+};
 struct DualOrder : StaticOrder {
     __host__ __device__ bool next(int i, Unit& u) const { const bool ok = StaticOrder::next(i >> 1, u); u.src = i & 1; return ok; }
 };
@@ -72,6 +78,10 @@
 __device__ __forceinline__ float sigmoid_f(float x) { return __builtin_amdgcn_rcpf(1.f + __builtin_amdgcn_exp2f(-1.4426950408889634f * x)); }
 __device__ __forceinline__ u32x4 pack8(f32x4 v0, f32x4 v1) { u32x4 w; w.x = cvt_pk_bf16(v0[0], v0[1]); w.y = cvt_pk_bf16(v0[2], v0[3]); w.z = cvt_pk_bf16(v1[0], v1[1]); w.w = cvt_pk_bf16(v1[2], v1[3]); return w; }
 
+#ifndef GATES_U8
+#define GATES_U8 1
+#endif
+typedef unsigned u32x2 __attribute__((ext_vector_type(2)));
 constexpr int IN_TILES = 25;
 constexpr int INQ_TILES = 42;
 struct EpiInProj {
@@ -140,13 +150,25 @@
 #pragma unroll
             for (int ai = 0; ai < 2; ++ai)
 #pragma unroll
-                for (int m = 0; m < 4; ++m) { const size_t off = (size_t)(row0 + ai * HALF + m * 16) * 4096 + col0; const float r = rs[ai][m]; f32x4 r0, r1, s0, s1;
+                for (int m = 0; m < 4; ++m) { const size_t off = (size_t)(row0 + ai * HALF + m * 16) * 4096 + col0; const float r = rs[ai][m];
+#if GATES_U8
+                    unsigned wa[2] = {0u, 0u}, wb[2] = {0u, 0u};
+#pragma unroll
+                    for (int n = 0; n < 2; ++n)
+#pragma unroll
+                        for (int j = 0; j < 4; ++j) {
+                            const float a = sigmoid_f((float)acc[ai][0][m][n][j] * (r * sc[0][n][j])), b = sigmoid_f((float)acc[ai][1][m][n][j] * (r * sc[1][n][j]));
+                            wa[n] |= (unsigned)__builtin_rintf(a * 255.f) << (8 * j); wb[n] |= (unsigned)fmaxf(__builtin_rintf(b * 255.f), 1.f) << (8 * j); }
+                    *(u32x2*)((unsigned char*)gr + off) = (u32x2){wa[0], wa[1]}; *(u32x2*)((unsigned char*)gs + off) = (u32x2){wb[0], wb[1]};
+#else
+                    f32x4 r0, r1, s0, s1;
 #pragma unroll
                     for (int j = 0; j < 4; ++j) {
                         const float a0 = sigmoid_f((float)acc[ai][0][m][0][j] * (r * sc[0][0][j])), a1 = sigmoid_f((float)acc[ai][0][m][1][j] * (r * sc[0][1][j]));
                         s0[j] = fmaxf(sigmoid_f((float)acc[ai][1][m][0][j] * (r * sc[1][0][j])), T); s1[j] = fmaxf(sigmoid_f((float)acc[ai][1][m][1][j] * (r * sc[1][1][j])), T);
                         r0[j] = a0 * __builtin_amdgcn_rcpf(s0[j]); r1[j] = a1 * __builtin_amdgcn_rcpf(s1[j]); }
                     *(u32x4*)(gr + off) = pack8(r0, r1); *(u32x4*)(gs + off) = pack8(s0, s1);
+#endif
                     __builtin_amdgcn_sched_barrier(0); }
             return;
         }
@@ -168,6 +190,28 @@
 struct EpiMix {
     static constexpr bool PERM = true, AFTER_DRAIN = false, DUAL = true, I8 = false; typedef f32x4 acc_t;
     const bf16_t* gr; const bf16_t* gs; bf16_t* mixed;
+#if GATES_U8
+    template <bool FINAL> __device__ __forceinline__ void run(f32x4 (&acc)[2][2][4][2], const Unit& u, int wr, int wc, int fr, int fq) const {
+        const int row0 = u.pm * BM + wr * 64 + fr, col0 = u.pn * BM + wc * 32 + 8 * fq;
+        const unsigned char* ga8 = (const unsigned char*)gr; const unsigned char* gb8 = (const unsigned char*)gs;
+        u32x2 pa[2] = {}, pb[2], na[2] = {}, nb[2];
+        { const size_t off = (size_t)row0 * 4096 + col0; pb[0] = *(const u32x2*)(gb8 + off); pb[1] = *(const u32x2*)(gb8 + off + HALF);
+          if (!FINAL) { pa[0] = *(const u32x2*)(ga8 + off); pa[1] = *(const u32x2*)(ga8 + off + HALF); } }
+#pragma unroll
+        for (int it = 0; it < 8; ++it) { const int ai = it >> 2, m = it & 3; const size_t off = (size_t)(row0 + ai * HALF + m * 16) * 4096 + col0;
+            if (it + 1 < 8) { const size_t offn = (size_t)(row0 + ((it + 1) >> 2) * HALF + ((it + 1) & 3) * 16) * 4096 + col0; nb[0] = *(const u32x2*)(gb8 + offn); nb[1] = *(const u32x2*)(gb8 + offn + HALF);
+                if (!FINAL) { na[0] = *(const u32x2*)(ga8 + offn); na[1] = *(const u32x2*)(ga8 + offn + HALF); } }
+#pragma unroll
+            for (int bj = 0; bj < 2; ++bj) { f32x4 v0 = acc[ai][bj][m][0], v1 = acc[ai][bj][m][1];
+#pragma unroll
+                for (int j = 0; j < 4; ++j) {
+                    const float b0 = (float)((pb[bj].x >> (8 * j)) & 255u), b1 = (float)((pb[bj].y >> (8 * j)) & 255u);
+                    if (FINAL) { v0[j] *= b0 * (1.f / 255.f); v1[j] *= b1 * (1.f / 255.f); }
+                    else { v0[j] *= (float)((pa[bj].x >> (8 * j)) & 255u) * __builtin_amdgcn_rcpf(b0); v1[j] *= (float)((pa[bj].y >> (8 * j)) & 255u) * __builtin_amdgcn_rcpf(b1); } }
+                if (FINAL) *(u32x4*)(mixed + off + bj * HALF) = pack8(v0, v1); else { acc[ai][bj][m][0] = v0; acc[ai][bj][m][1] = v1; } }
+            pb[0] = nb[0]; pb[1] = nb[1]; if (!FINAL) { pa[0] = na[0]; pa[1] = na[1]; } }
+    }
+#else
     template <bool FINAL> __device__ __forceinline__ void run(f32x4 (&acc)[2][2][4][2], const Unit& u, int wr, int wc, int fr, int fq) const {
         const int row0 = u.pm * BM + wr * 64 + fr, col0 = u.pn * BM + wc * 32 + 8 * fq; const bf16_t* g = FINAL ? gs : gr;
         u32x4 b[2], bn[2];
@@ -181,6 +225,7 @@
                 if (FINAL) *(u32x4*)(mixed + off + bj * HALF) = pack8(v0, v1); else { acc[ai][bj][m][0] = v0; acc[ai][bj][m][1] = v1; } }
             b[0] = bn[0]; b[1] = bn[1]; }
     }
+#endif
     __device__ __forceinline__ void mid(f32x4 (&acc)[2][2][4][2], const Unit& u, int wr, int wc, int fr, int fq) const { run<false>(acc, u, wr, wc, fr, fq); }
     __device__ __forceinline__ void operator()(f32x4 (&acc)[2][2][4][2], const Unit& u, int wr, int wc, int fr, int fq) const { run<true>(acc, u, wr, wc, fr, fq); }
 };
@@ -429,7 +474,7 @@
 constexpr int D = 128, PITCH = 2048;
 constexpr float SCALE = 0.08838834764831845f;
 constexpr float THR = 8.f;
-constexpr bool WSKIP = false;
+constexpr bool WSKIP = true;
 constexpr int NW = 8, QBLK = 32, KVBLK = 64, QB = NW * QBLK;
 constexpr int SHM_V = KVBLK * D * 2, SHM_K = KVBLK * D * 2;
 constexpr int LDS_BIAS = 2 * SHM_V + 2 * SHM_K + NW * 64 * 4;
@@ -583,10 +628,10 @@
     __syncthreads();
 #define HALF_STEP(PX0, PX1, mnX, alX, PY0, PY1, alY, t, KB, VB, SB) do {                                                      \
         SBAR(); qkt<KB, SK>(PX0, PX1, K_lds, r32, hi, S.qr, ACT(t), BIAS_T(t));                                             \
-        finishSM(PY0, PY1, alY, l_reg, pa0, pa1, pa2, pa3); SBAR();                                                           \
+        if (!SK || ACT((t) - 1)) finishSM(PY0, PY1, alY, l_reg, pa0, pa1, pa2, pa3); SBAR();     \
         if ((t) + 1 < NT) { if constexpr (F32) { VMW(); SWRITE_KF(SB); SBAR(); SLOAD_F((const float*)Vh, KBASE((t) + 1)); }  \
                             else { SLOAD_H(Kh, Vh, KBASE((t) + 1)); } SBAR(); }                                               \
-        pv_tile<VB, SK>(o, vb0, pa0, pa1, pa2, pa3, ACT((t) - 1)); MASKT(PX0, PX1, (t)); partialSM(PX0, PX1, m_reg, mnX, alX);                                        \
+        pv_tile<VB, SK>(o, vb0, pa0, pa1, pa2, pa3, ACT((t) - 1)); if (!SK || ACT(t)) { MASKT(PX0, PX1, (t)); partialSM(PX0, PX1, m_reg, mnX, alX); } else { mnX = m_reg; alX = 1.f; } \
         __syncthreads();                                                                                                      \
         if ((t) + 1 < NT) { VMW(); if constexpr (F32) { SWRITE_VF(SB); SBAR(); if ((t) + 2 < NT) SLOAD_F((const float*)Kh, KBASE((t) + 2)); } \
                             else { SWRITE_H(SB); } }                                                                          \
@@ -605,14 +650,14 @@
 #pragma unroll
         for (int d0 = 0; d0 < 8; ++d0) S.qr[d0] = load8<TIn>(nxt.Q + (size_t)(wid * QBLK) * PITCH + qoff + d0 * 16); }
     SBAR();
-    finishSM(pA0, pA1, alA, l_reg, pa0, pa1, pa2, pa3); SBAR();
+    if (!SK || ACT(even ? NT - 2 : NT - 1)) finishSM(pA0, pA1, alA, l_reg, pa0, pa1, pa2, pa3); SBAR();
     if constexpr (F32) {
 #pragma unroll
         for (int e = 8; e < 16; ++e) S.tq[e] = *(const f32x4*)QROW(e); SBAR(); }
 #undef QROW
     pv_tile<0, SK>(o, vb0, pa0, pa1, pa2, pa3, ACT(even ? NT - 2 : NT - 1));
-    if (even) { MASKT(pB0, pB1, NT - 1); partialSM(pB0, pB1, m_reg, mnB, alB); __syncthreads(); RESC(alB);
-        finishSM(pB0, pB1, alB, l_reg, pa0, pa1, pa2, pa3); SBAR(); pv_tile<1, SK>(o, vb0, pa0, pa1, pa2, pa3, ACT(NT - 1)); }
+    if (even) { const bool aL = !SK || ACT(NT - 1); if (aL) { MASKT(pB0, pB1, NT - 1); partialSM(pB0, pB1, m_reg, mnB, alB); } else { mnB = m_reg; alB = 1.f; } __syncthreads(); RESC(alB);
+        if (aL) finishSM(pB0, pB1, alB, l_reg, pa0, pa1, pa2, pa3); SBAR(); pv_tile<1, SK>(o, vb0, pa0, pa1, pa2, pa3, ACT(NT - 1)); }
     SBAR(); SEAM_K0();
     if (hi == 0) li_l[r32] = l_reg; asm volatile("s_waitcnt lgkmcnt(0)" ::: "memory");
     float rli[16];
@@ -753,8 +798,14 @@
 #ifndef PROBE8_SKIP_BF16
 #define PROBE8_SKIP_BF16 0
 #endif
+#ifndef DEFER_ALL
+#define DEFER_ALL 1
+#endif
+#ifndef DEFER_WD
+#define DEFER_WD 1
+#endif
 #ifndef FFN_I8_TILES
-#define FFN_I8_TILES 78
+#define FFN_I8_TILES 82
 #endif
 #ifndef MK_N_LAUNCHES
 #define MK_N_LAUNCHES 1
@@ -991,7 +1042,8 @@
         LAS float* scr = (LAS float*)(L + RING_OFF + wave * 16640);
         const float* g1 = args.in[1]; const float* g2 = args.in[9];
         constexpr int I_IN = 64 * 96, I_FA = 64 * 4, I_GT = 64 * 168, I_A = 32 * 64, I_O = 64 * 64, I_G = 64 * 172, I_D = 172 * 64;
-        constexpr int NITEMS = I_IN + I_FA + I_GT + 2 * I_A + I_O + 2 * I_G + I_D, P0_SHIFT = I_IN + I_FA + I_GT;
+        static_assert(!DEFER_ALL || DEFER_WD, "DEFER_ALL needs DEFER_WD");
+        constexpr int NITEMS = I_IN + I_FA + I_GT + (DEFER_ALL ? 0 : 2 * I_A + I_O + 2 * I_G) + (DEFER_WD ? 0 : I_D), P0_SHIFT = DEFER_ALL ? 0 : I_IN + I_FA + I_GT;
 #ifdef PROBE_P0
 #define PCM(x) (args.pad ? nullptr : (x))
 #define PWT(x) (args.pad ? HID : (x))
@@ -1049,12 +1101,12 @@
             v4u p[8];
             if (gw < N_INQ) { const GAS v4u* src = (const GAS v4u*)(WIN + (size_t)(N_IN + gw) * DM) + 2 * lane;
 #pragma unroll
-                for (int j = 0; j < 4; ++j) { p[2 * j] = src[128 * j]; p[2 * j + 1] = src[128 * j + 1]; } }
+                for (int j = 0; j < 4; ++j) { p[2 * j] = __builtin_nontemporal_load(src + 128 * j); p[2 * j + 1] = __builtin_nontemporal_load(src + 128 * j + 1); } }
             for (int n = gw; n < N_INQ; n += NGW) {
                 v4u pn[8];
                 if (n + NGW < N_INQ) { const GAS v4u* src = (const GAS v4u*)(WIN + (size_t)(N_IN + n + NGW) * DM) + 2 * lane;
 #pragma unroll
-                    for (int j = 0; j < 4; ++j) { pn[2 * j] = src[128 * j]; pn[2 * j + 1] = src[128 * j + 1]; } }
+                    for (int j = 0; j < 4; ++j) { pn[2 * j] = __builtin_nontemporal_load(src + 128 * j); pn[2 * j + 1] = __builtin_nontemporal_load(src + 128 * j + 1); } }
                 const float mxv = __builtin_bit_cast(float, __hip_atomic_load(cm + n, RLX_AGENT)); const float sc = mxv > 0.f ? 127.f / mxv : 0.f;
                 GAS v4u* dst = (GAS v4u*)(WINQ + (size_t)n * DM) + lane;
 #pragma unroll
@@ -1075,7 +1127,30 @@
           pg8::TailOrder S; S.init(M, N_INQ, G, bx); S.nfull = (G == 256) ? 9 : (1 << 30); S.c0 = 64;
           typedef pg8::EpiGates8<WS_Q4 + (size_t)3 * M * 2048 * 2, WS_KB, WS_VB> EpiG;
           EpiG E{SX, (const unsigned*)(ctl + CW_CMAXG), ws, SGA, SGB};
-          pg8::gemm_phase<EpiG, pg8::TailOrder, PG_ALIGN, PG_SP2>(L + RING_OFF, g, S, E); }
+#if DEFER_ALL
+          const int scut = 1 + (bx & 7);
+          { pg8::RangeOrder<pg8::TailOrder> R1{S, 0, scut}; pg8::gemm_phase<EpiG, pg8::RangeOrder<pg8::TailOrder>, PG_ALIGN, PG_SP2>(L + RING_OFF, g, R1, E); }
+          VM_WAIT(); __syncthreads();
+          if (!dummy) {
+              LAS float* scr = (LAS float*)(L + RING_OFF + wave * 16640);
+              const float* g2 = args.in[9];
+              constexpr int I_A = 32 * 64, I_O = 64 * 64, I_G = 64 * 172, NDEF = 2 * I_A + I_O + 2 * I_G;
+              for (int it = gw; it < NDEF; it += NGW) {
+                  int r = it;
+                  if (r < I_A) { const int kb = r / 64, nb = r % 64; p0_item(args.in[6], DM, 64 * nb, 64, nullptr, WA, 2048, 64 * nb, 64 * kb, scr, lane); continue; } r -= I_A;
+                  if (r < I_A) { const int kb = r / 64, nb = r % 64; p0_item(args.in[7], DM, 64 * nb, 64, nullptr, WB, 2048, 64 * nb, 64 * kb, scr, lane); continue; } r -= I_A;
+                  if (r < I_O) { const int kb = r / 64, nb = r % 64; p0_item(args.in[8], DM, 64 * nb, 64, nullptr, WO, DM, 64 * nb, 64 * kb, scr, lane); continue; } r -= I_O;
+                  if (r < I_G) { const int kb = r / 172, nb = r % 172, n0 = 64 * nb; p0_item(args.in[10], D_FF, n0, 64, g2, WGU, DM, 256 * (n0 >> 7) + (n0 & 127), 64 * kb, scr, lane, (unsigned*)(ctl + CW_CMAX)); continue; } r -= I_G;
+                  { const int kb = r / 172, nb = r % 172, n0 = 64 * nb; p0_item(args.in[11], D_FF, n0, 64, g2, WGU, DM, 256 * (n0 >> 7) + 128 + (n0 & 127), 64 * kb, scr, lane, (unsigned*)(ctl + CW_CMAX)); }
+              }
+              LDS_WAIT();
+          }
+          VM_WAIT(); __syncthreads();
+          { pg8::RangeOrder<pg8::TailOrder> R2{S, scut, 1 << 30}; pg8::gemm_phase<EpiG, pg8::RangeOrder<pg8::TailOrder>, PG_ALIGN, PG_SP2>(L + RING_OFF, g, R2, E); }
+#else
+          pg8::gemm_phase<EpiG, pg8::TailOrder, PG_ALIGN, PG_SP2>(L + RING_OFF, g, S, E);
+#endif
+        }
         if (BOTH(2)) GRID_BAR();
     }
 
@@ -1097,7 +1172,7 @@
                     float v_[8]; const float* lp_ = LF + ((size_t)(bh_ >> 4) * SEQ + s0_) * 16 + (bh_ & 15); \
                     _Pragma("unroll") for (int i_ = 0; i_ < 8; ++i_) v_[i_] = (s0_ < nk_) ? lp_[(size_t)i_ * 16] : 0.f; \
                     _Pragma("unroll") for (int i_ = 1; i_ < 8; ++i_) v_[i_] += v_[i_ - 1]; \
-                    float incl_ = v_[7]; _Pragma("unroll") for (int o_ = 1; o_ < 64; o_ <<= 1) { const float t_ = __shfl_up(incl_, o_); if (lane >= o_) incl_ += t_; } \
+                    float incl_ = v_[7]; const int ln_ = tq_ & 63; _Pragma("unroll") for (int o_ = 1; o_ < 64; o_ <<= 1) { const float t_ = __builtin_bit_cast(float, __builtin_amdgcn_ds_bpermute(((ln_ - o_) & 63) << 2, __builtin_bit_cast(int, incl_))); if (ln_ >= o_) incl_ += t_; }     \
                     if (lane == 63) wtot[wave] = incl_; __syncthreads(); \
                     float off_ = incl_ - v_[7]; for (int w_ = 0; w_ < wave; ++w_) off_ += wtot[w_]; \
                     if (s0_ < nk_) { _Pragma("unroll") for (int i_ = 0; i_ < 8; ++i_) tb_[s0_ + i_] = off_ + v_[i_]; } __syncthreads(); \
@@ -1196,6 +1271,8 @@
             if (s[0] == 12345.678f) ((float*)HID)[tid] = s[1] + s[2] + s[3];
         } else
 #endif
+        for (int pass7 = 0; pass7 < 2; ++pass7) {
+        if ((pass7 == 0) == ((wave & 1) == 0))
         {
             v4u p[8];
             if (gw < M) { const GAS v4u* src = (const GAS v4u*)(X1B + (size_t)gw * DM) + 2 * lane;
@@ -1223,18 +1300,19 @@
                 for (int j = 0; j < 8; ++j) p[j] = pn[j];
             }
         }
+        else
         {
             const unsigned* cm = (const unsigned*)(ctl + CW_CMAX);
             constexpr int NQ = FFN_I8 ? FFN_I8_TILES * 256 : 0;
             v4u p[8];
             if (gw < NQ) { const GAS v4u* src = (const GAS v4u*)(WGU + (size_t)gw * DM) + 2 * lane;
 #pragma unroll
-                for (int j = 0; j < 4; ++j) { p[2 * j] = src[128 * j]; p[2 * j + 1] = src[128 * j + 1]; } }
+                for (int j = 0; j < 4; ++j) { p[2 * j] = __builtin_nontemporal_load(src + 128 * j); p[2 * j + 1] = __builtin_nontemporal_load(src + 128 * j + 1); } }
             for (int n = gw; n < NQ; n += NGW) {
                 v4u pn[8];
                 if (n + NGW < NQ) { const GAS v4u* src = (const GAS v4u*)(WGU + (size_t)(n + NGW) * DM) + 2 * lane;
 #pragma unroll
-                    for (int j = 0; j < 4; ++j) { pn[2 * j] = src[128 * j]; pn[2 * j + 1] = src[128 * j + 1]; } }
+                    for (int j = 0; j < 4; ++j) { pn[2 * j] = __builtin_nontemporal_load(src + 128 * j); pn[2 * j + 1] = __builtin_nontemporal_load(src + 128 * j + 1); } }
                 const float mxv = __builtin_bit_cast(float, __hip_atomic_load(cm + n, RLX_AGENT)); const float sc = mxv > 0.f ? 127.f / mxv : 0.f;
                 GAS v4u* dst = (GAS v4u*)(WGQ + (size_t)n * DM) + lane;
 #pragma unroll
@@ -1242,6 +1320,7 @@
 #pragma unroll
                 for (int j = 0; j < 8; ++j) p[j] = pn[j];
             }
+        }
         }
         if (BOTH(7)) GRID_BAR();
     }
@@ -1255,6 +1334,17 @@
 #endif
             { pg8::EpiSwiGLU8 E{SA, (const unsigned*)(ctl + CW_CMAX), HID};
             pg8::gemm_phase<pg8::EpiSwiGLU8, pg8::StaticOrder, PG_ALIGN, PG_SP2>(L + RING_OFF, g8, S, E); } }
+#if DEFER_WD
+        if (!dummy) {
+            const int rem = (FFN_I8_TILES * 64) % G, nl = G - rem;
+            if (bx >= rem) {
+                VM_WAIT(); __syncthreads();
+                LAS float* scr = (LAS float*)(L + RING_OFF + wave * 16640);
+                for (int r = (bx - rem) * NWAVES + wave; r < 172 * 64; r += nl * NWAVES) { const int kb = r / 64, nb = r % 64; p0_item(args.in[12], DM, 64 * nb, 64, nullptr, WD, D_FF, 64 * nb, 64 * kb, scr, lane); }
+                LDS_WAIT();
+            }
+        }
+#endif
         if (FFN_I8_TILES < 86 && !(PROBE8_SKIP_BF16 && dummy)) {
             VM_WAIT(); __syncthreads();
             pg8::Gemm g{X1B, WGU + (size_t)FFN_I8_TILES * 256 * DM, M, (86 - FFN_I8_TILES) * 256, DM, nullptr, nullptr}; pg8::StaticOrder S; S.init(M, (86 - FFN_I8_TILES) * 256, G, bx);
@@ -1285,7 +1375,7 @@
             GAS f32x4* or0 = (GAS f32x4*)(ob + (size_t)m * DM) + 2 * lane; GAS f32x4* or1 = or0 + (size_t)NGW * (DM / 4); const GAS f32x4* gr = (const GAS f32x4*)fg + 2 * lane;
             v4u p[8], q[8]; float s0 = 0.f, s1 = 0.f;
 #pragma unroll
-            for (int j = 0; j < 8; ++j) { p[j] = xr0[64 * j]; q[j] = xr1[64 * j]; }
+            for (int j = 0; j < 8; ++j) { p[j] = __builtin_nontemporal_load(xr0 + 64 * j); q[j] = __builtin_nontemporal_load(xr1 + 64 * j); }
 #pragma unroll
             for (int j = 0; j < 8; ++j) {
 #pragma unroll
@@ -1296,7 +1386,7 @@
             for (int j = 0; j < 8; ++j) { const f32x4 g0 = gr[128 * j], g1 = gr[128 * j + 1];
                 const f32x4 a0 = {pg8::bf_lo(p[j].x), pg8::bf_hi(p[j].x), pg8::bf_lo(p[j].y), pg8::bf_hi(p[j].y)}, a1 = {pg8::bf_lo(p[j].z), pg8::bf_hi(p[j].z), pg8::bf_lo(p[j].w), pg8::bf_hi(p[j].w)};
                 const f32x4 b0 = {pg8::bf_lo(q[j].x), pg8::bf_hi(q[j].x), pg8::bf_lo(q[j].y), pg8::bf_hi(q[j].y)}, b1 = {pg8::bf_lo(q[j].z), pg8::bf_hi(q[j].z), pg8::bf_lo(q[j].w), pg8::bf_hi(q[j].w)};
-                or0[128 * j] = a0 * rs0 * g0; or0[128 * j + 1] = a1 * rs0 * g1; or1[128 * j] = b0 * rs1 * g0; or1[128 * j + 1] = b1 * rs1 * g1; }
+                __builtin_nontemporal_store(a0 * rs0 * g0, or0 + 128 * j); __builtin_nontemporal_store(a1 * rs0 * g1, or0 + 128 * j + 1); __builtin_nontemporal_store(b0 * rs1 * g0, or1 + 128 * j); __builtin_nontemporal_store(b1 * rs1 * g1, or1 + 128 * j + 1); }
         }
     }
 #undef IN
```

Result: faster. 5.222 ms (median of 3 runs) (-2.3%).
